# Kernel tuning notes

Hardware: AMD Instinct MI355X
Metric: run time of the kernel (lower is better)

Reference implementation:

```python
"""Hybrid streaming-encoder trunk: DEPTH post-norm (DeepNorm) residual layers, each with
(1) a parallel-head-group token mixer (GLA chunked gated linear attention group + short
gated depthwise-conv group) sharing one combined input projection and one output
projection, and (2) a PEER product-key single-neuron expert channel mixer. Both sub-layers
are modulated per sequence by a conditioning vector c through adaLN shift/scale/gate.
All token mixing is chunk-causal with CHUNK = 64.

Inputs:  x (BATCH, SEQ, D_MODEL) float32, c (BATCH, D_MODEL) float32, per-layer weights
         stacked on a leading DEPTH axis.
Output:  (BATCH, SEQ, D_MODEL).
"""
import jax, jax.numpy as jnp
from jax import lax
import numpy as np

D_MODEL = 2048
BATCH = 8
SEQ = 2048
DEPTH = 4

CHUNK = 64
MIX_WIDTH = D_MODEL
GLA_WIDTH = D_MODEL // 2
GLA_HEADS = 4
GLA_KEY_WIDTH = GLA_WIDTH // 2
GLA_DK = GLA_KEY_WIDTH // GLA_HEADS
GLA_DV = GLA_WIDTH // GLA_HEADS
GLA_GATE_RANK = 16
GLA_GATE_TAU = 16.0
CONV_WIDTH = MIX_WIDTH - GLA_WIDTH
CONV_K = 3
IN_PROJ_WIDTH = 2 * GLA_KEY_WIDTH + 2 * GLA_WIDTH + GLA_GATE_RANK + 3 * CONV_WIDTH
PEER_HEADS = 8
N_KEYS = 128
N_EXPERTS = N_KEYS * N_KEYS
PEER_TOPK = 16
PEER_QDIM = 256
PEER_HALF = PEER_QDIM // 2
PEER_TOKEN_BLOCK = 128
DEEPNORM_ALPHA = (2.0 * DEPTH) ** 0.25
DEEPNORM_BETA = (8.0 * DEPTH) ** -0.25
EPS = 1e-5


def layer_norm(x, g, b):
    xf = x.astype(jnp.float32)
    mu = jnp.mean(xf, axis=-1, keepdims=True)
    var = jnp.mean(jnp.square(xf - mu), axis=-1, keepdims=True)
    y = (xf - mu) * lax.rsqrt(var + EPS) * g.astype(jnp.float32) + b.astype(jnp.float32)
    return y.astype(x.dtype)


def rms_norm(x, g):
    xf = x.astype(jnp.float32)
    y = xf * lax.rsqrt(jnp.mean(jnp.square(xf), axis=-1, keepdims=True) + EPS) * g.astype(jnp.float32)
    return y.astype(x.dtype)


def gla_chunk_state(q, k, v, a_lr, w_gate2, b_gate):
    """Gated linear attention with low-rank data-dependent decay.
    State S (H, DK, DV): S <- diag(alpha_t) S + k_t v_t^T. Frames of chunk c read the state
    at the end of chunk c (own chunk + all earlier frames): o_i = q_i^T S_c.
    q, k: (B,S,GLA_KEY_WIDTH); v: (B,S,GLA_WIDTH); a_lr: (B,S,RANK). Returns (B,S,H,DV) f32."""
    bsz, seq, _ = q.shape
    nc = seq // CHUNK
    f32 = jnp.float32
    qf = q.astype(f32).reshape(bsz, nc, CHUNK, GLA_HEADS, GLA_DK) * (GLA_DK ** -0.5)
    kf = k.astype(f32).reshape(bsz, nc, CHUNK, GLA_HEADS, GLA_DK)
    vf = v.astype(f32).reshape(bsz, nc, CHUNK, GLA_HEADS, GLA_DV)
    gate_logit = jnp.einsum('bsr,rk->bsk', a_lr.astype(f32), w_gate2.astype(f32)) + b_gate.astype(f32)
    log_a = (jax.nn.log_sigmoid(gate_logit) / GLA_GATE_TAU).reshape(bsz, nc, CHUNK, GLA_HEADS, GLA_DK)
    cum = jnp.cumsum(log_a, axis=2)
    total = cum[:, :, -1]
    k_dec = kf * jnp.exp(total[:, :, None] - cum)

    def step(state, xs):
        dec, kc, vc, qc = xs
        state = jnp.exp(dec)[..., None] * state + jnp.einsum('blhk,blhv->bhkv', kc, vc)
        return state, jnp.einsum('blhk,bhkv->blhv', qc, state)

    xs = (jnp.moveaxis(total, 1, 0), jnp.moveaxis(k_dec, 1, 0),
          jnp.moveaxis(vf, 1, 0), jnp.moveaxis(qf, 1, 0))
    init = jnp.zeros((bsz, GLA_HEADS, GLA_DK, GLA_DV), f32)
    _, o = lax.scan(step, init, xs)
    return jnp.moveaxis(o, 0, 1).reshape(bsz, seq, GLA_HEADS, GLA_DV)


def token_mixer(h, w_in, w_gate2, b_gate, gla_norm_g, conv_w, conv_norm_g, w_out):
    """Parallel head groups: GLA group (4 heads, 1024 wide) + short gated conv group
    (1024 depthwise channels). One combined input projection, one output projection."""
    bsz, seq, _ = h.shape
    proj = jnp.einsum('bsd,de->bse', h, w_in)
    widths = [GLA_KEY_WIDTH, GLA_KEY_WIDTH, GLA_WIDTH, GLA_WIDTH, GLA_GATE_RANK,
              CONV_WIDTH, CONV_WIDTH, CONV_WIDTH]
    split_at = np.cumsum(widths)[:-1].tolist()
    q, k, v, r, a_lr, cb, cc, ch = jnp.split(proj, split_at, axis=-1)

    o = gla_chunk_state(q, k, v, a_lr, w_gate2, b_gate).astype(h.dtype)
    o = rms_norm(o, gla_norm_g) * jax.nn.silu(r.reshape(bsz, seq, GLA_HEADS, GLA_DV))
    y_gla = o.reshape(bsz, seq, GLA_WIDTH)

    u = cc * ch
    up = jnp.pad(u, ((0, 0), (CONV_K - 1, 0), (0, 0)))
    conv = conv_w[0] * up[:, :-2] + conv_w[1] * up[:, 1:-1] + conv_w[2] * up[:, 2:]
    y_conv = rms_norm(cb * conv, conv_norm_g)

    y = jnp.concatenate([y_gla, y_conv], axis=-1)
    return jnp.einsum('bse,ed->bsd', y, w_out)


def peer_ffn(h, wq, keys, u_tab, v_tab):
    """PEER: 8 retrieval heads, product keys (2 x N_KEYS sub-keys per head), top-16 per
    half -> 256 candidates -> top-16, softmax gates; expert e adds g_e * v_e * gelu(u_e . x)."""
    bsz, seq, dm = h.shape
    t = bsz * seq
    xt = h.reshape(t, dm)
    q = jnp.einsum('td,de->te', xt, wq).reshape(t, PEER_HEADS, 2, PEER_HALF)
    s = jnp.einsum('thpd,hpnd->thpn', q, keys).astype(jnp.float32)
    sv, si = lax.top_k(s, PEER_TOPK)
    cand = sv[:, :, 0, :, None] + sv[:, :, 1, None, :]
    cv, ci = lax.top_k(cand.reshape(t, PEER_HEADS, PEER_TOPK * PEER_TOPK), PEER_TOPK)
    e1 = jnp.take_along_axis(si[:, :, 0], ci // PEER_TOPK, axis=-1)
    e2 = jnp.take_along_axis(si[:, :, 1], ci % PEER_TOPK, axis=-1)
    experts = e1 * N_KEYS + e2
    gates = jax.nn.softmax(cv, axis=-1).astype(h.dtype)

    nb = t // PEER_TOKEN_BLOCK

    def block(args):
        xb, eb, gb = args
        a = jnp.einsum('thkd,td->thk', u_tab[eb], xb)
        return jnp.einsum('thk,thkd->td', gb * jax.nn.gelu(a), v_tab[eb])

    y = lax.map(block, (xt.reshape(nb, PEER_TOKEN_BLOCK, dm),
                        experts.reshape(nb, PEER_TOKEN_BLOCK, PEER_HEADS, PEER_TOPK),
                        gates.reshape(nb, PEER_TOKEN_BLOCK, PEER_HEADS, PEER_TOPK)))
    return y.reshape(bsz, seq, dm)


def setup_inputs(seed: int = 0) -> dict:
    key = jax.random.key(seed)
    ks = jax.random.split(key, 20)
    nrm = lambda k, shape, s: jax.random.normal(k, shape, jnp.float32) * s
    L, D = DEPTH, D_MODEL
    return {
        "x": nrm(ks[0], (BATCH, SEQ, D), 1.0),
        "c": nrm(ks[1], (BATCH, D), 1.0),
        "ada_w": nrm(ks[2], (L, D, 6 * D), 0.2 * D ** -0.5),
        "ada_b": nrm(ks[3], (L, 6 * D), 0.01),
        "w_in": nrm(ks[4], (L, D, IN_PROJ_WIDTH), D ** -0.5),
        "w_gate2": nrm(ks[5], (L, GLA_GATE_RANK, GLA_KEY_WIDTH), GLA_GATE_RANK ** -0.5),
        "b_gate": nrm(ks[6], (L, GLA_KEY_WIDTH), 0.1),
        "gla_norm_g": 1.0 + nrm(ks[7], (L, GLA_DV), 0.02),
        "conv_w": nrm(ks[8], (L, CONV_K, CONV_WIDTH), CONV_K ** -0.5),
        "conv_norm_g": 1.0 + nrm(ks[9], (L, CONV_WIDTH), 0.02),
        "w_out": nrm(ks[10], (L, MIX_WIDTH, D), DEEPNORM_BETA * MIX_WIDTH ** -0.5),
        "ln1_g": 1.0 + nrm(ks[11], (L, D), 0.02),
        "ln1_b": nrm(ks[12], (L, D), 0.02),
        "peer_wq": nrm(ks[13], (L, D, PEER_HEADS * PEER_QDIM), D ** -0.5),
        "peer_keys": nrm(ks[14], (L, PEER_HEADS, 2, N_KEYS, PEER_HALF), PEER_HALF ** -0.5),
        "peer_u": nrm(ks[15], (L, N_EXPERTS, D), D ** -0.5),
        "peer_v": nrm(ks[16], (L, N_EXPERTS, D), DEEPNORM_BETA * PEER_HEADS ** -0.5),
        "ln2_g": 1.0 + nrm(ks[17], (L, D), 0.02),
        "ln2_b": nrm(ks[18], (L, D), 0.02),
    }


def reference(x, c, ada_w, ada_b, w_in, w_gate2, b_gate, gla_norm_g, conv_w, conv_norm_g,
              w_out, ln1_g, ln1_b, peer_wq, peer_keys, peer_u, peer_v, ln2_g, ln2_b):
    c_act = jax.nn.silu(c)
    for l in range(DEPTH):
        mod = jnp.einsum('bd,de->be', c_act, ada_w[l]) + ada_b[l]
        sh1, sc1, g1, sh2, sc2, g2 = jnp.split(mod[:, None, :], 6, axis=-1)
        h = x * (1.0 + sc1) + sh1
        mix = token_mixer(h, w_in[l], w_gate2[l], b_gate[l], gla_norm_g[l], conv_w[l],
                          conv_norm_g[l], w_out[l])
        x = layer_norm(DEEPNORM_ALPHA * x + (1.0 + g1) * mix, ln1_g[l], ln1_b[l])
        h = x * (1.0 + sc2) + sh2
        ffn = peer_ffn(h, peer_wq[l], peer_keys[l], peer_u[l], peer_v[l])
        x = layer_norm(DEEPNORM_ALPHA * x + (1.0 + g2) * ffn, ln2_g[l], ln2_b[l])
    return x
```

## Files before the change

kernel.hip:

```cpp
#include <hip/hip_runtime.h>
#include <cstdio>
#include <cstdint>
namespace pg8 {
#define PG8_LAS __attribute__((address_space(3)))
typedef unsigned short bf16_t;
typedef short bf16x8 __attribute__((ext_vector_type(8)));
typedef float f32x4 __attribute__((ext_vector_type(4)));
typedef unsigned u32x4 __attribute__((ext_vector_type(4)));
constexpr int BM = 256, BK = 64, HALF = 128, HTB = HALF * BK * 2  , STAGE_BYTES = 8 * HTB, NXCD = 8, WGM = 8;

__host__ __device__ __forceinline__ int lds_byte(int r, int c) { const int st = (r >> 4) * 2 + (c >> 5), rr = r & 15, cc = c & 31, ob = rr * 64 + cc * 2; return st * 1024 + (ob ^ (((ob >> 9) & 1) << 5)); }
__host__ __device__ __forceinline__ void stage_rc(int b, int& R, int& C) { const int st = b / 1024, sb = b % 1024, swz = sb ^ (((sb >> 9) & 1) << 5); R = (st >> 1) * 16 + swz / 64; C = (st & 1) * 32 + (swz % 64) / 2; }
__host__ __device__ __forceinline__ int perm32(int rho) { const int n = rho >> 4, i = rho & 15; return 8 * (i >> 2) + 4 * n + (i & 3); }

struct Unit { int pm, pn; };
struct Gemm { const bf16_t* A; const bf16_t* Bt; int M, N, K; };

struct StaticOrder {
    int nM, nN, nwg, G, c;
    __host__ __device__ void init(int M, int N, int G_, int c_) { nM = M / BM; nN = N / BM; nwg = nM * nN; G = G_; c = c_; }
    __host__ __device__ bool next(int i, Unit& u) const {
        const long L = (long)i * G + c; if (L >= nwg) return false;
        int wgid = (int)L; { const int q = nwg / NXCD, r = nwg % NXCD, xcd = wgid % NXCD, off = wgid / NXCD; wgid = (xcd < r ? xcd * (q + 1) : r * (q + 1) + (xcd - r) * q) + off; }
        const int nig = WGM * nN, gid = wgid / nig, fm = gid * WGM, gsz = (nM - fm) < WGM ? (nM - fm) : WGM;
        u.pm = fm + ((wgid % nig) % gsz); u.pn = (wgid % nig) / gsz; return true;
    }
    __device__ __forceinline__ void a_ready(const Unit&) const {}
    __device__ __forceinline__ void done(const Unit&) const {}
};
typedef __bf16 bf16x2_t __attribute__((ext_vector_type(2)));
__device__ __forceinline__ unsigned cvt_pk_bf16(float lo, float hi) { bf16x2_t r; r.x = (__bf16)lo; r.y = (__bf16)hi; return __builtin_bit_cast(unsigned, r); }
struct EpiBf16P {
    static constexpr bool PERM = true, AFTER_DRAIN = false;
    bf16_t* O; int ldc;
    __device__ __forceinline__ void operator()(const f32x4 (&acc)[2][2][4][2], const Unit& u, int wr, int wc, int fr, int fq) const {
        const int row0 = u.pm * BM + wr * 64 + fr, col0 = u.pn * BM + wc * 32 + 8 * fq;
#pragma unroll
        for (int ai = 0; ai < 2; ++ai)
#pragma unroll
            for (int m = 0; m < 4; ++m) { bf16_t* rowp = O + (size_t)(row0 + ai * HALF + m * 16) * ldc + col0;
#pragma unroll
                for (int bj = 0; bj < 2; ++bj) { const f32x4 v0 = acc[ai][bj][m][0], v1 = acc[ai][bj][m][1];
                    u32x4 w; w.x = cvt_pk_bf16(v0[0], v0[1]); w.y = cvt_pk_bf16(v0[2], v0[3]); w.z = cvt_pk_bf16(v1[0], v1[1]); w.w = cvt_pk_bf16(v1[2], v1[3]);
                    *(u32x4*)(rowp + bj * HALF) = w; } }
    }
};
struct EpiResid {
    static constexpr bool PERM = false, AFTER_DRAIN = false;
    float* Z; const float* X; const float* gate; float alpha;
    __device__ __forceinline__ void operator()(const f32x4 (&acc)[2][2][4][2], const Unit& u, int wr, int wc, int fr, int fq) const {
        const int row0 = u.pm * BM + wr * 64 + fr, col0 = u.pn * BM + wc * 32 + 4 * fq;
        const float* gb = gate + (size_t)(u.pm >> 3) * (6 * 2048) + col0;
        f32x4 gv[2][2];
#pragma unroll
        for (int bj = 0; bj < 2; ++bj)
#pragma unroll
            for (int n = 0; n < 2; ++n) gv[bj][n] = *(const f32x4*)(gb + bj * HALF + n * 16) + 1.0f;
#pragma unroll
        for (int ai = 0; ai < 2; ++ai)
#pragma unroll
            for (int m = 0; m < 4; ++m) { const size_t off = (size_t)(row0 + ai * HALF + m * 16) * 2048 + col0;
#pragma unroll
                for (int bj = 0; bj < 2; ++bj)
#pragma unroll
                    for (int n = 0; n < 2; ++n) { const f32x4 xv = *(const f32x4*)(X + off + bj * HALF + n * 16);
                        *(f32x4*)(Z + off + bj * HALF + n * 16) = xv * alpha + gv[bj][n] * acc[ai][bj][m][n]; }
                asm volatile("" ::: "memory"); }
    }
};
template <class Epi, class Sched, bool ALIGN_EPI = false, bool SP2 = false>
__device__ __forceinline__ void gemm_phase(PG8_LAS unsigned char* lds, const Gemm g, const Sched& S, const Epi& E, const int tid_in) {
    const int tid = tid_in, wid = __builtin_amdgcn_readfirstlane(tid >> 6), lane = tid & 63, wr = wid >> 2, wc = wid & 3, fr = lane & 15, fq = lane >> 4;
    const int K = g.K, nt = K / BK;
    unsigned voffA[2], voffB[2];
#pragma unroll
    for (int i = 0; i < 2; ++i) { int R, C; stage_rc(tid * 16 + i * 8192, R, C); const int Rb = Epi::PERM ? ((R & ~31) + perm32(R & 31)) : R;
        voffA[i] = (unsigned)(R * K + C) * 2u; voffB[i] = (unsigned)(Rb * K + C) * 2u; }
    const size_t kstep = (size_t)(BK * 2);
    const size_t hstep = (size_t)HALF * K * 2;
    const size_t tstep = 2 * hstep;
    const unsigned ldsw = (unsigned)wid * 1024u;
    const int aoff = lds_byte(wr * 64 + fr, fq * 8), boff = lds_byte(wc * 32 + fr, fq * 8);
#define PG8_SA(b, h) (((b) * 2 + (h)) * HTB)
#define PG8_SB(b, h) ((4 + (b) * 2 + (h)) * HTB)
#define PG8_STAGE(bufoff, gbase, voff) do { _Pragma("unroll") for (int _i = 0; _i < 2; ++_i) \
        __builtin_amdgcn_global_load_lds((const unsigned*)((const char*)(gbase) + (voff)[_i]), (PG8_LAS unsigned*)(lds + (bufoff) + ldsw + _i * 8192), 16, 0, 0); } while (0)
#define PG8_LDA(dst, b, h) do { _Pragma("unroll") for (int m = 0; m < 4; ++m) _Pragma("unroll") for (int k = 0; k < 2; ++k) dst[m][k] = *(const PG8_LAS bf16x8*)(lds + PG8_SA(b, h) + aoff + m * 2048 + k * 1024); } while (0)
#define PG8_LDB(dst, b, h) do { _Pragma("unroll") for (int n = 0; n < 2; ++n) _Pragma("unroll") for (int k = 0; k < 2; ++k) dst[n][k] = *(const PG8_LAS bf16x8*)(lds + PG8_SB(b, h) + boff + n * 2048 + k * 1024); } while (0)
#define PG8_MMA(ai, bj, At, Bt) do { __builtin_amdgcn_s_setprio(1); _Pragma("unroll") for (int m = 0; m < 4; ++m) _Pragma("unroll") for (int n = 0; n < 2; ++n) _Pragma("unroll") for (int k = 0; k < 2; ++k) \
        acc[ai][bj][m][n] = __builtin_amdgcn_mfma_f32_16x16x32_bf16(Bt[n][k], At[m][k], acc[ai][bj][m][n], 0, 0, 0); __builtin_amdgcn_s_setprio(0); } while (0)
#define PG8_WAIT_V(n) asm volatile("s_waitcnt vmcnt(" #n ")" ::: "memory")
#define PG8_WAIT_L(n) asm volatile("s_waitcnt lgkmcnt(" #n ")" ::: "memory")
#define PG8_BAR __builtin_amdgcn_s_barrier()
#define PG8_SCHED __builtin_amdgcn_sched_barrier(0)
    Unit cur, nxt; int ui = 0;
    if (!S.next(0, cur)) return;
    f32x4 acc[2][2][4][2];
#pragma unroll
    for (int a = 0; a < 2; ++a)
#pragma unroll
        for (int b = 0; b < 2; ++b)
#pragma unroll
            for (int m = 0; m < 4; ++m)
#pragma unroll
                for (int n = 0; n < 2; ++n) acc[a][b][m][n] = (f32x4){0.f, 0.f, 0.f, 0.f};
    bf16x8 At[4][2], B0[2][2], B1[2][2];
    const char* cA = (const char*)g.A + (size_t)cur.pm * tstep; const char* cB = (const char*)g.Bt + (size_t)cur.pn * tstep;
    S.a_ready(cur);
    if constexpr (SP2) {
        PG8_STAGE(PG8_SB(0, 0), cB, voffB); PG8_STAGE(PG8_SB(0, 1), cB + hstep, voffB); PG8_STAGE(PG8_SA(0, 0), cA, voffA); PG8_STAGE(PG8_SA(0, 1), cA + hstep, voffA);
        if (wr == 1) PG8_BAR;
        PG8_WAIT_V(2); PG8_BAR;
        PG8_STAGE(PG8_SB(1, 0), cB + kstep, voffB); PG8_STAGE(PG8_SA(1, 0), cA + kstep, voffA); PG8_STAGE(PG8_SB(1, 1), cB + hstep + kstep, voffB);
        PG8_WAIT_V(6); PG8_BAR;
    } else {
        PG8_STAGE(PG8_SB(0, 0), cB, voffB); PG8_STAGE(PG8_SA(0, 0), cA, voffA); PG8_STAGE(PG8_SB(0, 1), cB + hstep, voffB); PG8_STAGE(PG8_SA(0, 1), cA + hstep, voffA);
        if (wr == 1) PG8_BAR;
        PG8_WAIT_V(4); PG8_BAR;
        PG8_STAGE(PG8_SB(1, 0), cB + kstep, voffB); PG8_STAGE(PG8_SA(1, 0), cA + kstep, voffA); PG8_STAGE(PG8_SB(1, 1), cB + hstep + kstep, voffB);
        PG8_WAIT_V(6); PG8_BAR;
    }
    for (;;) {
        const bool has_next = S.next(ui + 1, nxt);
        const char* nA = has_next ? (const char*)g.A + (size_t)nxt.pm * tstep : cA; const char* nB = has_next ? (const char*)g.Bt + (size_t)nxt.pn * tstep : cB;
        for (int t = 0; t < nt; t += 2) {
            const bool last = (t == nt - 2);
            const char* a1 = cA + (size_t)(t + 1) * kstep;
            const char* a2 = last ? nA : cA + (size_t)(t + 2) * kstep; const char* b2 = last ? nB : cB + (size_t)(t + 2) * kstep;
            const char* a3 = a2 + kstep; const char* b3 = b2 + kstep;
            if (last && has_next) S.a_ready(nxt);
            if constexpr (SP2) {
            PG8_LDB(B0, 0, 0); PG8_LDB(B1, 0, 1); PG8_SCHED; PG8_LDA(At, 0, 0); PG8_STAGE(PG8_SA(1, 1), a1 + hstep, voffA);
            PG8_WAIT_V(8); PG8_WAIT_L(0); PG8_BAR; PG8_MMA(0, 0, At, B0); PG8_MMA(0, 1, At, B1); PG8_BAR; PG8_SCHED;
            PG8_LDA(At, 0, 1); PG8_STAGE(PG8_SB(0, 0), b2, voffB); PG8_STAGE(PG8_SB(0, 1), b2 + hstep, voffB); PG8_STAGE(PG8_SA(0, 0), a2, voffA);
            PG8_WAIT_V(8); PG8_WAIT_L(0); PG8_BAR; PG8_MMA(1, 0, At, B0); PG8_MMA(1, 1, At, B1); PG8_BAR; PG8_SCHED;
            PG8_LDB(B0, 1, 0); PG8_LDB(B1, 1, 1); PG8_SCHED; PG8_LDA(At, 1, 0); PG8_STAGE(PG8_SA(0, 1), a2 + hstep, voffA);
            PG8_WAIT_V(8); PG8_WAIT_L(0); PG8_BAR; PG8_MMA(0, 0, At, B0); PG8_MMA(0, 1, At, B1); PG8_BAR; PG8_SCHED;
            PG8_LDA(At, 1, 1); PG8_STAGE(PG8_SB(1, 0), b3, voffB); PG8_STAGE(PG8_SB(1, 1), b3 + hstep, voffB); PG8_STAGE(PG8_SA(1, 0), a3, voffA);
            PG8_WAIT_V(8); PG8_WAIT_L(0); PG8_BAR; PG8_MMA(1, 0, At, B0); PG8_MMA(1, 1, At, B1); PG8_BAR; PG8_SCHED;
            } else {
            PG8_LDB(B0, 0, 0); PG8_SCHED; PG8_LDA(At, 0, 0); PG8_STAGE(PG8_SA(1, 1), a1 + hstep, voffA);
            PG8_WAIT_L(8); PG8_BAR; PG8_WAIT_L(0); PG8_MMA(0, 0, At, B0); PG8_BAR; PG8_SCHED;
            PG8_LDB(B1, 0, 1); PG8_STAGE(PG8_SB(0, 0), b2, voffB);
            PG8_BAR; PG8_WAIT_L(0); PG8_MMA(0, 1, At, B1); PG8_BAR;
            PG8_LDA(At, 0, 1); PG8_STAGE(PG8_SA(0, 0), a2, voffA);
            PG8_BAR; PG8_WAIT_L(0); PG8_MMA(1, 0, At, B0); PG8_BAR; PG8_SCHED;
            PG8_STAGE(PG8_SB(0, 1), b2 + hstep, voffB);
            PG8_WAIT_V(6); PG8_BAR; PG8_MMA(1, 1, At, B1); PG8_BAR;
            PG8_LDB(B0, 1, 0); PG8_SCHED; PG8_LDA(At, 1, 0); PG8_STAGE(PG8_SA(0, 1), a2 + hstep, voffA);
            PG8_WAIT_L(8); PG8_BAR; PG8_WAIT_L(0); PG8_MMA(0, 0, At, B0); PG8_BAR; PG8_SCHED;
            PG8_LDB(B1, 1, 1); PG8_STAGE(PG8_SB(1, 0), b3, voffB);
            PG8_BAR; PG8_WAIT_L(0); PG8_MMA(0, 1, At, B1); PG8_BAR;
            PG8_LDA(At, 1, 1); PG8_STAGE(PG8_SA(1, 0), a3, voffA);
            PG8_BAR; PG8_WAIT_L(0); PG8_MMA(1, 0, At, B0); PG8_BAR; PG8_SCHED;
            PG8_STAGE(PG8_SB(1, 1), b3 + hstep, voffB);
            PG8_WAIT_V(6); PG8_BAR; PG8_MMA(1, 1, At, B1); PG8_BAR;
            }
        }
        if constexpr (ALIGN_EPI) { if (wr == 0) PG8_BAR; }
        if constexpr (!Epi::AFTER_DRAIN) { E(acc, cur, wr, wc, fr, fq); S.done(cur); }
        if (!has_next) break;
#pragma unroll
        for (int a = 0; a < 2; ++a)
#pragma unroll
            for (int b = 0; b < 2; ++b)
#pragma unroll
                for (int m = 0; m < 4; ++m)
#pragma unroll
                    for (int n = 0; n < 2; ++n) acc[a][b][m][n] = (f32x4){0.f, 0.f, 0.f, 0.f};
        cur = nxt; cA = nA; cB = nB; ++ui;
        if constexpr (ALIGN_EPI) { if (wr == 1) PG8_BAR; }
    }
    PG8_WAIT_V(0);
    if constexpr (!ALIGN_EPI) { if (wr == 0) PG8_BAR; }
    PG8_BAR;
    if constexpr (Epi::AFTER_DRAIN) { E.fused(acc, cur, wr, wc, fr, fq, lds, wid, lane); S.done(cur); }
#undef PG8_SA
#undef PG8_SB
#undef PG8_STAGE
#undef PG8_LDA
#undef PG8_LDB
#undef PG8_MMA
#undef PG8_WAIT_V
#undef PG8_WAIT_L
#undef PG8_BAR
#undef PG8_SCHED
}
}
#define XB_TMO      128
#define XB_XCNT(j)  (256  + 64 * (j))
#define XB_XSUB(j)  (1280 + 64 * (j))
#define XB_XGEN(j)  (2304 + 64 * (j))
#define XB_TOP      3328
#define XB_TOPGEN   3392
#define XCD_BAR_WORDS 3456
#define XB_SPIN_CAP (1u << 18)
#define LAS __attribute__((address_space(3)))

__device__ __forceinline__ unsigned xb_ld(unsigned* p)              { return __hip_atomic_load(p, __ATOMIC_RELAXED, __HIP_MEMORY_SCOPE_AGENT); }
__device__ __forceinline__ unsigned xb_add(unsigned* p, unsigned v) { return __hip_atomic_fetch_add(p, v, __ATOMIC_RELAXED, __HIP_MEMORY_SCOPE_AGENT); }
__device__ __forceinline__ unsigned xb_xcc_id() { return (unsigned)__builtin_amdgcn_s_getreg((3 << 11) | 20) & 0xFu; }
#define XB_SPIN(cond, bar) do { unsigned _sp = 0; while (cond) { __builtin_amdgcn_s_sleep(1); \
    if ((++_sp & 255u) == 0u) { if (xb_ld(&(bar)[XB_TMO])) break; if (_sp > XB_SPIN_CAP) { atomicAdd(&(bar)[XB_TMO], 1u); break; } } } } while (0)

struct XcdBarrier {
    unsigned* bar; unsigned x;
    volatile LAS unsigned* st;
};

__device__ __forceinline__ XcdBarrier xcd_barrier_post(unsigned* bar, volatile LAS unsigned* st) {
    XcdBarrier b; b.bar = bar; b.x = xb_xcc_id(); b.st = st;
    if (threadIdx.x == 0) (void)xb_add(&bar[XB_XCNT(b.x)], 1u);
    return b;
}
__device__ __forceinline__ void xcd_barrier_complete(unsigned* bar, unsigned x, unsigned& nloc, unsigned& nx) {
    const unsigned G = gridDim.x * gridDim.y * gridDim.z;
    unsigned sum, cnt, mine, sp = 0u;
    for (;;) {
        sum = 0u; cnt = 0u; mine = 0u;
#pragma unroll
        for (unsigned j = 0; j < 16; ++j) { const unsigned c = xb_ld(&bar[XB_XCNT(j)]); sum += c; cnt += (c > 0u) ? 1u : 0u; mine = (j == x) ? c : mine; }
        if (sum == G) break;
        __builtin_amdgcn_s_sleep(1);
        if ((++sp & 255u) == 0u) { if (xb_ld(&bar[XB_TMO])) break; if (sp > XB_SPIN_CAP) { atomicAdd(&bar[XB_TMO], 1u); break; } }
    }
    nloc = mine > 0u ? mine : 1u; nx = cnt > 0u ? cnt : 1u;
}

__device__ __forceinline__ void xcd_barrier(const XcdBarrier& b) {
    asm volatile("s_waitcnt vmcnt(0)" ::: "memory");
    __syncthreads();
    if (threadIdx.x == 0) {
        unsigned* bar = b.bar;
        __builtin_amdgcn_s_waitcnt(0);
        unsigned nloc = b.st[0], nx = b.st[1];
        if (nloc == 0u) { xcd_barrier_complete(bar, b.x, nloc, nx); b.st[0] = nloc; b.st[1] = nx; }
        const unsigned old = xb_add(&bar[XB_XSUB(b.x)], 1u);
        const unsigned gen = old / nloc;
        if (old + 1u == (gen + 1u) * nloc) {
            __builtin_amdgcn_fence(__ATOMIC_RELEASE, "agent");
            asm volatile("s_waitcnt vmcnt(0)" ::: "memory");
            const unsigned og = xb_add(&bar[XB_TOP], 1u);
            const unsigned tg = og / nx;
            if (og + 1u == (tg + 1u) * nx) xb_add(&bar[XB_TOPGEN], 1u);
            else XB_SPIN(xb_ld(&bar[XB_TOPGEN]) == tg, bar);
            __builtin_amdgcn_fence(__ATOMIC_ACQUIRE, "agent");
            xb_add(&bar[XB_XGEN(b.x)], 1u);
            asm volatile("s_waitcnt vmcnt(0)" ::: "memory");
        } else {
            XB_SPIN(xb_ld(&bar[XB_XGEN(b.x)]) == gen, bar);
            __builtin_amdgcn_fence(__ATOMIC_ACQUIRE, "agent");
            asm volatile("s_waitcnt vmcnt(0)" ::: "memory");
        }
    }
    __syncthreads();
}
constexpr int D = 2048, NB = 8, SEQ = 2048, NL = 4, T = NB * SEQ;
constexpr int NCH = SEQ / 64, NCHUNK = T / 64;
constexpr int GKW = 512, RANK = 16;
constexpr int INW = 6160, NP = 6144;
constexpr int NE = 16384;
constexpr float ALPHA = 1.6817928305074290f, EPS = 1e-5f;
constexpr int PQ = 0, PK = 512, PV = 1024, PR = 2048, PCB = 3072, PCC = 4096, PCH = 5120;
constexpr int NWAVES = 8, NTHREADS = 512;
constexpr int NPHASES = 2 + 7 * NL;

constexpr size_t MiB = 1u << 20;
constexpr size_t WS_CTL = 0, CTL_ZERO_BYTES = 1 * MiB;
constexpr size_t WS_MOD = 1 * MiB, WS_PART = 3 * MiB, WS_KEYS = 15 * MiB, WS_DTOT = 17 * MiB, WS_WIN = 18 * MiB, WS_WOUT = 115 * MiB, WS_WQ = 147 * MiB;
constexpr size_t WS_UT = 179 * MiB, WS_VT = 435 * MiB, WS_H = 691 * MiB, WS_PROJ = 755 * MiB, WS_E = 947 * MiB, WS_OGLA = 979 * MiB, WS_Y = 1043 * MiB;
constexpr size_t WS_Z = 1107 * MiB, WS_X1 = 1235 * MiB, WS_X = 1363 * MiB, WS_Q = 1491 * MiB, WS_H2 = 1555 * MiB, WS_HQ8 = 1619 * MiB, WS_END = 1651 * MiB;
constexpr size_t WS_SU = 17 * MiB + 512 * 1024, WS_SV = 17 * MiB + 768 * 1024, WS_HSC = 2 * MiB + 640 * 1024;
static_assert(WS_WIN + (size_t)NL * INW * D * 2 <= WS_WOUT && WS_PART + (size_t)NL * 8 * NB * 6 * D * 4 <= WS_KEYS && WS_MOD + (size_t)NL * NB * 6 * D * 4 <= WS_PART, "ws map");
constexpr int CW_BAR = 4096;

constexpr int RING_OFF = 0, RING_BYTES = 131072, LDSCTL_OFF = RING_BYTES, LDS_BYTES = 147456;

#define GAS __attribute__((address_space(1)))
typedef unsigned short bf16;
typedef unsigned v4u __attribute__((ext_vector_type(4)));
typedef unsigned v2u __attribute__((ext_vector_type(2)));
typedef float f32x4 __attribute__((ext_vector_type(4)));
typedef float f32x16 __attribute__((ext_vector_type(16)));
typedef short bf16x8 __attribute__((ext_vector_type(8)));
typedef __bf16 bf16x2v __attribute__((ext_vector_type(2)));
#define LDS_WAIT() asm volatile("s_waitcnt lgkmcnt(0)" ::: "memory")

__device__ __forceinline__ unsigned pk2(float lo, float hi) { return pg8::cvt_pk_bf16(lo, hi); }
__device__ __forceinline__ float dot2bf(unsigned w, unsigned x, float acc) { return __builtin_amdgcn_fdot2_f32_bf16(__builtin_bit_cast(bf16x2v, w), __builtin_bit_cast(bf16x2v, x), acc, false); }
__device__ __forceinline__ float bflo(unsigned u) { return __uint_as_float(u << 16); }
__device__ __forceinline__ float bfhi(unsigned u) { return __uint_as_float(u & 0xffff0000u); }
__device__ __forceinline__ float silu_f(float x) { return x / (1.0f + __expf(-x)); }
__device__ __forceinline__ float logsigmoid_f(float x) { return fminf(x, 0.0f) - log1pf(__expf(-fabsf(x))); }
__device__ __forceinline__ float gelu_tanh_f(float x) { const float u = 0.7978845608028654f * (x + 0.044715f * x * x * x); return 0.5f * x * (1.0f + tanhf(u)); }
__device__ __forceinline__ float wave_sum(float v) {
#pragma unroll
    for (int o = 1; o < 64; o <<= 1) v += __shfl_xor(v, o);
    return v;
}

struct Args { const float* in[19]; float* out; unsigned char* ws; int ph_lo, ph_hi; };

__device__ __forceinline__ void transpose_item(const float* W, int ldw, int col0, bf16* WTrows, int k0, int nvalid, LAS float* scr, int lane) {
    const int n = lane & 31;
#pragma unroll 8
    for (int i = 0; i < 32; ++i) { const int kk = 2 * i + (lane >> 5); scr[kk * 33 + n] = (n < nvalid) ? W[(size_t)(k0 + kk) * ldw + col0 + n] : 0.f; }
    LDS_WAIT(); asm volatile("" ::: "memory");
    const int c = lane & 7;
#pragma unroll
    for (int j = 0; j < 4; ++j) { const int nn = (lane >> 3) + 8 * j; const LAS float* s = scr + (8 * c) * 33 + nn;
        v4u o; o.x = pk2(s[0 * 33], s[1 * 33]); o.y = pk2(s[2 * 33], s[3 * 33]); o.z = pk2(s[4 * 33], s[5 * 33]); o.w = pk2(s[6 * 33], s[7 * 33]);
        if (nn < nvalid) *(v4u*)(WTrows + (size_t)nn * D + k0 + 8 * c) = o; }
    LDS_WAIT(); asm volatile("" ::: "memory");
}
__device__ __forceinline__ void cvt_stream(const float* src, bf16* dst, size_t n4, size_t i0, size_t stride) {
    for (size_t i = i0; i < n4; i += stride) { const f32x4 v = ((const f32x4*)src)[i]; v2u o; o.x = pk2(v.x, v.y); o.y = pk2(v.z, v.w); ((v2u*)dst)[i] = o; }
}
__device__ __forceinline__ void ph_prologue_a(const Args& a, LAS unsigned char* lds, int tid, int lane, int wave, int bx, int G) {
    const int gw = bx * NWAVES + wave, NGW = G * NWAVES;
    LAS float* cact = (LAS float*)lds;
    for (int i = tid; i < NB * D; i += NTHREADS) { const int b = i / D, d = i % D; cact[d * 8 + b] = silu_f(a.in[1][i]); }
    __syncthreads();
    float* part = (float*)(a.ws + WS_PART);
    for (int it = gw; it < NL * 8 * 48; it += NGW) {
        const int cg = it % 48, dr = (it / 48) % 8, l = it / 384;
        f32x4 acc[8];
#pragma unroll
        for (int b = 0; b < 8; ++b) acc[b] = (f32x4){0.f, 0.f, 0.f, 0.f};
        const float* w = a.in[2] + ((size_t)l * D + dr * 256) * (6 * D) + cg * 256 + lane * 4;
#pragma unroll 4
        for (int d = 0; d < 256; ++d) {
            const f32x4 wv = *(const f32x4*)(w + (size_t)d * (6 * D));
            const f32x4 c0 = *(const LAS f32x4*)(cact + (dr * 256 + d) * 8), c1 = *(const LAS f32x4*)(cact + (dr * 256 + d) * 8 + 4);
            acc[0] += wv * c0.x; acc[1] += wv * c0.y; acc[2] += wv * c0.z; acc[3] += wv * c0.w;
            acc[4] += wv * c1.x; acc[5] += wv * c1.y; acc[6] += wv * c1.z; acc[7] += wv * c1.w;
        }
#pragma unroll
        for (int b = 0; b < 8; ++b) *(f32x4*)(part + (((size_t)l * 8 + dr) * NB + b) * (6 * D) + cg * 256 + lane * 4) = acc[b];
    }
    __syncthreads();
    LAS float* scr = (LAS float*)(lds + wave * 8448);
    bf16* winT = (bf16*)(a.ws + WS_WIN); bf16* woutT = (bf16*)(a.ws + WS_WOUT); bf16* wqT = (bf16*)(a.ws + WS_WQ);
    constexpr int IPL = 6144 + 32 + 2048 + 2048;
    for (int it = gw; it < NL * IPL; it += NGW) {
        const int l = it / IPL; int r = it % IPL;
        if (r < 6144) { const int nb = r % 192, kb = r / 192, n0 = nb * 32;
            transpose_item(a.in[4] + (size_t)l * D * INW, INW, n0 < 3072 ? n0 : n0 + 16, winT + ((size_t)l * INW + n0) * D, kb * 64, 32, scr, lane); continue; }
        r -= 6144;
        if (r < 32) { transpose_item(a.in[4] + (size_t)l * D * INW, INW, 3072, winT + ((size_t)l * INW + NP) * D, r * 64, 16, scr, lane); continue; }
        r -= 32;
        if (r < 2048) { const int nb = r % 64, kb = r / 64; transpose_item(a.in[10] + (size_t)l * D * D, D, nb * 32, woutT + ((size_t)l * D + nb * 32) * D, kb * 64, 32, scr, lane); continue; }
        r -= 2048;
        { const int nb = r % 64, kb = r / 64; transpose_item(a.in[13] + (size_t)l * D * D, D, nb * 32, wqT + ((size_t)l * D + nb * 32) * D, kb * 64, 32, scr, lane); }
    }
    const size_t i0 = (size_t)bx * NTHREADS + tid, stride = (size_t)G * NTHREADS;
    cvt_stream(a.in[14], (bf16*)(a.ws + WS_KEYS), (size_t)NL * 8 * 2 * 128 * 128 / 4, i0, stride);
    for (int row = gw; row < 2 * NL * NE; row += NGW) {
        const int tbl = row / (NL * NE), r = row % (NL * NE);
        const float* src = (tbl ? a.in[16] : a.in[15]) + (size_t)r * D;
        f32x4 v[8]; float mx = 0.f;
#pragma unroll
        for (int c8 = 0; c8 < 8; ++c8) { v[c8] = *(const f32x4*)(src + (c8 * 64 + lane) * 4); mx = fmaxf(mx, fmaxf(fmaxf(fabsf(v[c8].x), fabsf(v[c8].y)), fmaxf(fabsf(v[c8].z), fabsf(v[c8].w)))); }
#pragma unroll
        for (int o = 1; o < 64; o <<= 1) mx = fmaxf(mx, __shfl_xor(mx, o));
        const float inv = mx > 0.f ? 127.0f / mx : 0.f; const int off = tbl ? 128 : 0;
        unsigned dw[8];
#pragma unroll
        for (int c8 = 0; c8 < 8; ++c8) { const int q0 = (int)__builtin_rintf(v[c8].x * inv) + off, q1 = (int)__builtin_rintf(v[c8].y * inv) + off, q2 = (int)__builtin_rintf(v[c8].z * inv) + off, q3 = (int)__builtin_rintf(v[c8].w * inv) + off;
            dw[c8] = (unsigned)(q0 & 255) | ((unsigned)(q1 & 255) << 8) | ((unsigned)(q2 & 255) << 16) | ((unsigned)(q3 & 255) << 24); }
        unsigned char* dst = a.ws + (tbl ? WS_VT : WS_UT) + (size_t)r * D;
        *(v4u*)(dst + lane * 16) = (v4u){dw[0], dw[1], dw[2], dw[3]}; *(v4u*)(dst + (64 + lane) * 16) = (v4u){dw[4], dw[5], dw[6], dw[7]};
        if (lane == 0) ((float*)(a.ws + (tbl ? WS_SV : WS_SU)))[r] = mx * (1.0f / 127.0f);
    }
}

__device__ __forceinline__ void ln_tail(const float (&z)[32], int t, int lane, const float* g, const float* bta, float* xout, const float* sh, const float* sc, bf16* hout, unsigned char* q8, float* q8s) {
    float s = 0.f;
#pragma unroll
    for (int i = 0; i < 32; ++i) s += z[i];
    const float mu = wave_sum(s) * (1.0f / D);
    float q = 0.f;
#pragma unroll
    for (int i = 0; i < 32; ++i) { const float d = z[i] - mu; q += d * d; }
    const float rs = rsqrtf(wave_sum(q) * (1.0f / D) + EPS);
    float hv[32]; float mx = 0.f;
#pragma unroll
    for (int c = 0; c < 8; ++c) { const int col = (c * 64 + lane) * 4;
        const f32x4 g0 = *(const f32x4*)(g + col), b0 = *(const f32x4*)(bta + col);
        f32x4 x0;
        x0.x = (z[c * 4 + 0] - mu) * rs * g0.x + b0.x; x0.y = (z[c * 4 + 1] - mu) * rs * g0.y + b0.y; x0.z = (z[c * 4 + 2] - mu) * rs * g0.z + b0.z; x0.w = (z[c * 4 + 3] - mu) * rs * g0.w + b0.w;
        if (xout) *(f32x4*)(xout + (size_t)t * D + col) = x0;
        if (hout) { const f32x4 s0 = *(const f32x4*)(sc + col), h0 = *(const f32x4*)(sh + col);
            hv[c * 4] = x0.x * (1.f + s0.x) + h0.x; hv[c * 4 + 1] = x0.y * (1.f + s0.y) + h0.y; hv[c * 4 + 2] = x0.z * (1.f + s0.z) + h0.z; hv[c * 4 + 3] = x0.w * (1.f + s0.w) + h0.w;
            v2u o; o.x = pk2(hv[c * 4], hv[c * 4 + 1]); o.y = pk2(hv[c * 4 + 2], hv[c * 4 + 3]);
            *(v2u*)(hout + (size_t)t * D + col) = o;
            if (q8) {
                hv[c * 4] = bflo(o.x); hv[c * 4 + 1] = bfhi(o.x); hv[c * 4 + 2] = bflo(o.y); hv[c * 4 + 3] = bfhi(o.y);
                mx = fmaxf(mx, fmaxf(fmaxf(fabsf(hv[c * 4]), fabsf(hv[c * 4 + 1])), fmaxf(fabsf(hv[c * 4 + 2]), fabsf(hv[c * 4 + 3])))); } }
    }
    if (q8) {
#pragma unroll
        for (int o = 1; o < 64; o <<= 1) mx = fmaxf(mx, __shfl_xor(mx, o));
        const float inv = mx > 0.f ? 127.0f / mx : 0.f;
        unsigned dw[8];
#pragma unroll
        for (int c = 0; c < 8; ++c) { const int q0 = (int)__builtin_rintf(hv[c * 4] * inv), q1 = (int)__builtin_rintf(hv[c * 4 + 1] * inv), q2 = (int)__builtin_rintf(hv[c * 4 + 2] * inv), q3 = (int)__builtin_rintf(hv[c * 4 + 3] * inv);
            dw[c] = (unsigned)(q0 & 255) | ((unsigned)(q1 & 255) << 8) | ((unsigned)(q2 & 255) << 16) | ((unsigned)(q3 & 255) << 24); }
        unsigned char* dst = q8 + (size_t)t * D;
        *(v4u*)(dst + lane * 16) = (v4u){dw[0], dw[1], dw[2], dw[3]}; *(v4u*)(dst + (64 + lane) * 16) = (v4u){dw[4], dw[5], dw[6], dw[7]};
        if (lane == 0) q8s[t] = mx * (1.0f / 127.0f);
    }
}

__device__ __forceinline__ void ph_prologue_b(const Args& a, LAS unsigned char* lds, int tid, int lane, int wave, int bx, int G) {
    const float* part = (const float*)(a.ws + WS_PART); float* mod = (float*)(a.ws + WS_MOD);
    for (int i = bx * NTHREADS + tid; i < NL * NB * 6 * D / 4; i += G * NTHREADS) {
        const int idx = i * 4, e = idx % (6 * D), b = (idx / (6 * D)) % NB, l = idx / (6 * D * NB);
        f32x4 s = *(const f32x4*)(a.in[3] + l * 6 * D + e);
#pragma unroll
        for (int dr = 0; dr < 8; ++dr) s += *(const f32x4*)(part + (((size_t)l * 8 + dr) * NB + b) * (6 * D) + e);
        *(f32x4*)(mod + idx) = s;
    }
    LAS float* msh = (LAS float*)lds;
    bf16* hbuf = (bf16*)(a.ws + WS_H);
    for (int ch = bx; ch < NCHUNK; ch += G) {
        const int b = ch / NCH;
        for (int i = tid; i < 1024; i += NTHREADS) { const int e = i * 4;
            f32x4 s = *(const f32x4*)(a.in[3] + e);
#pragma unroll
            for (int dr = 0; dr < 8; ++dr) s += *(const f32x4*)(part + (((size_t)0 * 8 + dr) * NB + b) * (6 * D) + e);
            *(LAS f32x4*)(msh + e) = s; }
        __syncthreads();
        for (int i = 0; i < 8; ++i) { const int t = ch * 64 + wave * 8 + i;
#pragma unroll
            for (int c = 0; c < 4; ++c) { const int col = (c * 64 + lane) * 8;
                const f32x4 x0 = *(const f32x4*)(a.in[0] + (size_t)t * D + col), x1 = *(const f32x4*)(a.in[0] + (size_t)t * D + col + 4);
                const f32x4 h0 = *(const LAS f32x4*)(msh + col), h1 = *(const LAS f32x4*)(msh + col + 4), s0 = *(const LAS f32x4*)(msh + 2048 + col), s1 = *(const LAS f32x4*)(msh + 2048 + col + 4);
                v4u o; o.x = pk2(x0.x * (1.f + s0.x) + h0.x, x0.y * (1.f + s0.y) + h0.y); o.y = pk2(x0.z * (1.f + s0.z) + h0.z, x0.w * (1.f + s0.w) + h0.w);
                o.z = pk2(x1.x * (1.f + s1.x) + h1.x, x1.y * (1.f + s1.y) + h1.y); o.w = pk2(x1.z * (1.f + s1.z) + h1.z, x1.w * (1.f + s1.w) + h1.w);
                *(v4u*)(hbuf + (size_t)t * D + col) = o; } }
        __syncthreads();
    }
}

__device__ __forceinline__ void gate_prep(const Args& a, int l, LAS unsigned char* lds, int tid, int lane, int wave, int ch) {
    const bf16* hbuf = (const bf16*)(a.ws + WS_H); const bf16* waT = (const bf16*)(a.ws + WS_WIN) + ((size_t)l * INW + NP) * D;
    float* Ebuf = (float*)(a.ws + WS_E); float* dtot = (float*)(a.ws + WS_DTOT);
    const int t0 = ch * 64, l15 = lane & 15, lq = lane >> 4, mt = wave & 3, kh = wave >> 2;
    f32x4 acc = (f32x4){0.f, 0.f, 0.f, 0.f};
    const bf16* hA = hbuf + (size_t)(t0 + 16 * mt + l15) * D + kh * 1024 + 8 * lq;
    const bf16* wB = waT + (size_t)l15 * D + kh * 1024 + 8 * lq;
#pragma unroll 8
    for (int ks = 0; ks < 32; ++ks) { const bf16x8 av = *(const bf16x8*)(hA + 32 * ks), bv = *(const bf16x8*)(wB + 32 * ks); acc = __builtin_amdgcn_mfma_f32_16x16x32_bf16(av, bv, acc, 0, 0, 0); }
    LAS float* alr = (LAS float*)lds;
#pragma unroll
    for (int r = 0; r < 4; ++r) alr[(kh * 64 + 16 * mt + 4 * lq + r) * 16 + l15] = acc[r];
    __syncthreads();
    const int col = tid;
    float wg[16];
#pragma unroll
    for (int r = 0; r < 16; ++r) wg[r] = a.in[5][((size_t)l * RANK + r) * GKW + col];
    const float bgc = a.in[6][l * GKW + col];
    float tot = 0.f;
    for (int j = 0; j < 64; ++j) { float lg = bgc;
#pragma unroll
        for (int r4 = 0; r4 < 4; ++r4) { const f32x4 p = *(const LAS f32x4*)(alr + j * 16 + r4 * 4), q = *(const LAS f32x4*)(alr + (64 + j) * 16 + r4 * 4);
            lg += (p.x + q.x) * wg[r4 * 4] + (p.y + q.y) * wg[r4 * 4 + 1] + (p.z + q.z) * wg[r4 * 4 + 2] + (p.w + q.w) * wg[r4 * 4 + 3]; }
        tot += logsigmoid_f(lg) * (1.0f / 16.0f); }
    float run = 0.f;
    for (int j = 0; j < 64; ++j) { float lg = bgc;
#pragma unroll
        for (int r4 = 0; r4 < 4; ++r4) { const f32x4 p = *(const LAS f32x4*)(alr + j * 16 + r4 * 4), q = *(const LAS f32x4*)(alr + (64 + j) * 16 + r4 * 4);
            lg += (p.x + q.x) * wg[r4 * 4] + (p.y + q.y) * wg[r4 * 4 + 1] + (p.z + q.z) * wg[r4 * 4 + 2] + (p.w + q.w) * wg[r4 * 4 + 3]; }
        run += logsigmoid_f(lg) * (1.0f / 16.0f);
        Ebuf[(size_t)(t0 + j) * GKW + col] = __expf(tot - run); }
    dtot[(size_t)ch * GKW + col] = __expf(tot);
    __syncthreads();
}

__device__ __forceinline__ void gla_unit(const Args& a, LAS unsigned char* lds, int tid, int lane, int wave, int un) {
    const bf16* proj = (const bf16*)(a.ws + WS_PROJ); const float* Ebuf = (const float*)(a.ws + WS_E); const float* dtot = (const float*)(a.ws + WS_DTOT); float* ogla = (float*)(a.ws + WS_OGLA);
    const int dvs = un & 7, hh = (un >> 3) & 3, b = un >> 5;
    LAS bf16* kdT = (LAS bf16*)lds;
    LAS bf16* vT = (LAS bf16*)(lds + 18432);
    LAS bf16* ST = (LAS bf16*)(lds + 18432 + 4608);
    const int l15 = lane & 15, lq = lane >> 4, jl = tid >> 3, d16 = (tid & 7) * 16, dv4 = (tid & 7) * 4, jt = (wave & 3) * 16, dvt = (wave >> 2) * 16;
    f32x4 S0 = (f32x4){0.f, 0.f, 0.f, 0.f}, S1 = (f32x4){0.f, 0.f, 0.f, 0.f};
    v4u kn0[2], kn1[2]; f32x4 en0[4], en1[4]; v2u vn0, vn1; bf16x8 qn0[4], qn1[4], qc[4]; f32x4 dn0, dn1, dc;
#define GLA_LOAD(c, kn, en, vn, qn, dn) do { const int t0c = b * SEQ + (c) * 64; const bf16* pr = proj + (size_t)(t0c + jl) * NP; \
        kn[0] = *(const v4u*)(pr + PK + hh * 128 + d16); kn[1] = *(const v4u*)(pr + PK + hh * 128 + d16 + 8); \
        _Pragma("unroll") for (int i_ = 0; i_ < 4; ++i_) en[i_] = *(const f32x4*)(Ebuf + (size_t)(t0c + jl) * GKW + hh * 128 + d16 + 4 * i_); \
        vn = *(const v2u*)(pr + PV + hh * 256 + dvs * 32 + dv4); \
        _Pragma("unroll") for (int ks_ = 0; ks_ < 4; ++ks_) qn[ks_] = *(const bf16x8*)(proj + (size_t)(t0c + jt + l15) * NP + PQ + hh * 128 + 32 * ks_ + 8 * lq); \
        dn = *(const f32x4*)(dtot + (size_t)(b * NCH + (c)) * GKW + hh * 128 + 16 * wave + 4 * lq); } while (0)
#define GLA_PREP(kn, en, vn, qn, dn) do { \
        _Pragma("unroll") for (int i_ = 0; i_ < 16; ++i_) { const unsigned w_ = kn[i_ >> 3][(i_ & 7) >> 1]; const float kf_ = (i_ & 1) ? bfhi(w_) : bflo(w_); \
            kdT[(d16 + i_) * 72 + jl] = (bf16)(pk2(kf_ * en[i_ >> 2][i_ & 3], 0.f) & 0xffffu); } \
        _Pragma("unroll") for (int i_ = 0; i_ < 4; ++i_) { const unsigned w_ = vn[i_ >> 1]; vT[(dv4 + i_) * 72 + jl] = (bf16)((i_ & 1) ? (w_ >> 16) : (w_ & 0xffffu)); } \
        _Pragma("unroll") for (int ks_ = 0; ks_ < 4; ++ks_) qc[ks_] = qn[ks_]; \
        dc = dn; } while (0)
#define GLA_BODY(c) do { \
        S0 = S0 * dc; S1 = S1 * dc; \
        _Pragma("unroll") for (int ks = 0; ks < 2; ++ks) { \
            const bf16x8 A_ = *(const LAS bf16x8*)(kdT + (16 * wave + l15) * 72 + 32 * ks + 8 * lq); \
            const bf16x8 B0_ = *(const LAS bf16x8*)(vT + l15 * 72 + 32 * ks + 8 * lq), B1_ = *(const LAS bf16x8*)(vT + (16 + l15) * 72 + 32 * ks + 8 * lq); \
            S0 = __builtin_amdgcn_mfma_f32_16x16x32_bf16(A_, B0_, S0, 0, 0, 0); S1 = __builtin_amdgcn_mfma_f32_16x16x32_bf16(A_, B1_, S1, 0, 0, 0); } \
        { v2u w0_, w1_; w0_.x = pk2(S0.x, S0.y); w0_.y = pk2(S0.z, S0.w); w1_.x = pk2(S1.x, S1.y); w1_.y = pk2(S1.z, S1.w); \
          *(LAS v2u*)(ST + l15 * 136 + 16 * wave + 4 * lq) = w0_; *(LAS v2u*)(ST + (16 + l15) * 136 + 16 * wave + 4 * lq) = w1_; } \
        __syncthreads(); \
        f32x4 O_ = (f32x4){0.f, 0.f, 0.f, 0.f}; \
        _Pragma("unroll") for (int ks = 0; ks < 4; ++ks) { const bf16x8 A_ = *(const LAS bf16x8*)(ST + (dvt + l15) * 136 + 32 * ks + 8 * lq); O_ = __builtin_amdgcn_mfma_f32_16x16x32_bf16(A_, qc[ks], O_, 0, 0, 0); } \
        *(f32x4*)(ogla + (size_t)(b * SEQ + (c) * 64 + jt + l15) * 1024 + hh * 256 + dvs * 32 + dvt + 4 * lq) = O_ * 0.08838834764831845f; } while (0)
    GLA_LOAD(0, kn0, en0, vn0, qn0, dn0); GLA_LOAD(1, kn1, en1, vn1, qn1, dn1);
    GLA_PREP(kn0, en0, vn0, qn0, dn0);
    __syncthreads();
    for (int c = 0; c < NCH; c += 2) {
        if (c + 2 < NCH) GLA_LOAD(c + 2, kn0, en0, vn0, qn0, dn0);
        GLA_BODY(c);
        GLA_PREP(kn1, en1, vn1, qn1, dn1);
        __syncthreads();
        if (c + 3 < NCH) GLA_LOAD(c + 3, kn1, en1, vn1, qn1, dn1);
        GLA_BODY(c + 1);
        if (c + 2 < NCH) GLA_PREP(kn0, en0, vn0, qn0, dn0);
        __syncthreads();
    }
#undef GLA_BODY
#undef GLA_LOAD
#undef GLA_PREP
}

__device__ __forceinline__ void unpack16(const v4u& p0, const v4u& p1, float (&o)[16]) {
#pragma unroll
    for (int j = 0; j < 4; ++j) { o[2 * j] = bflo(p0[j]); o[2 * j + 1] = bfhi(p0[j]); o[8 + 2 * j] = bflo(p1[j]); o[8 + 2 * j + 1] = bfhi(p1[j]); }
}
__device__ __forceinline__ void mixpost_chunk(const Args& a, int l, int lane, int wave, int ch) {
    const bf16* proj = (const bf16*)(a.ws + WS_PROJ); const float* ogla = (const float*)(a.ws + WS_OGLA); bf16* ybuf = (bf16*)(a.ws + WS_Y);
    const int c0 = 16 * lane, tfirst = ch * 64 + wave * 8, sfirst = tfirst % SEQ;
    float gn[16], cw0[16], cw1[16], cw2[16], cn[16], u1[16], u2[16];
#pragma unroll
    for (int i = 0; i < 16; ++i) { gn[i] = a.in[7][l * 256 + ((c0 + i) & 255)]; cw0[i] = a.in[8][(size_t)l * 3072 + c0 + i]; cw1[i] = a.in[8][(size_t)l * 3072 + 1024 + c0 + i];
        cw2[i] = a.in[8][(size_t)l * 3072 + 2048 + c0 + i]; cn[i] = a.in[9][l * 1024 + c0 + i]; u1[i] = 0.f; u2[i] = 0.f; }
    if (sfirst >= 2) {
        float cc[16], chh[16];
        { const bf16* pr = proj + (size_t)(tfirst - 2) * NP; unpack16(*(const v4u*)(pr + PCC + c0), *(const v4u*)(pr + PCC + c0 + 8), cc); unpack16(*(const v4u*)(pr + PCH + c0), *(const v4u*)(pr + PCH + c0 + 8), chh); }
#pragma unroll
        for (int i = 0; i < 16; ++i) u2[i] = cc[i] * chh[i];
        { const bf16* pr = proj + (size_t)(tfirst - 1) * NP; unpack16(*(const v4u*)(pr + PCC + c0), *(const v4u*)(pr + PCC + c0 + 8), cc); unpack16(*(const v4u*)(pr + PCH + c0), *(const v4u*)(pr + PCH + c0 + 8), chh); }
#pragma unroll
        for (int i = 0; i < 16; ++i) u1[i] = cc[i] * chh[i];
    }
#pragma unroll 2
    for (int it = 0; it < 8; ++it) { const int t = tfirst + it; const bf16* pr = proj + (size_t)t * NP;
        float o[16], r[16], cb[16], cc[16], chh[16];
#pragma unroll
        for (int j = 0; j < 4; ++j) { const f32x4 v = *(const f32x4*)(ogla + (size_t)t * 1024 + c0 + 4 * j); o[4 * j] = v.x; o[4 * j + 1] = v.y; o[4 * j + 2] = v.z; o[4 * j + 3] = v.w; }
        unpack16(*(const v4u*)(pr + PR + c0), *(const v4u*)(pr + PR + c0 + 8), r);
        unpack16(*(const v4u*)(pr + PCB + c0), *(const v4u*)(pr + PCB + c0 + 8), cb);
        unpack16(*(const v4u*)(pr + PCC + c0), *(const v4u*)(pr + PCC + c0 + 8), cc);
        unpack16(*(const v4u*)(pr + PCH + c0), *(const v4u*)(pr + PCH + c0 + 8), chh);
        float ss = 0.f;
#pragma unroll
        for (int i = 0; i < 16; ++i) ss += o[i] * o[i];
        ss += __shfl_xor(ss, 1); ss += __shfl_xor(ss, 2); ss += __shfl_xor(ss, 4); ss += __shfl_xor(ss, 8);
        const float rg = rsqrtf(ss * (1.0f / 256.f) + EPS);
        float val[16]; float s2 = 0.f;
#pragma unroll
        for (int i = 0; i < 16; ++i) { const float u0 = cc[i] * chh[i]; val[i] = cb[i] * (cw0[i] * u2[i] + cw1[i] * u1[i] + cw2[i] * u0); s2 += val[i] * val[i]; u2[i] = u1[i]; u1[i] = u0; }
        const float rc = rsqrtf(wave_sum(s2) * (1.0f / 1024.f) + EPS);
        v4u y0, y1, y2, y3;
#pragma unroll
        for (int j = 0; j < 4; ++j) {
            y0[j] = pk2(o[2 * j] * rg * gn[2 * j] * silu_f(r[2 * j]), o[2 * j + 1] * rg * gn[2 * j + 1] * silu_f(r[2 * j + 1]));
            y1[j] = pk2(o[8 + 2 * j] * rg * gn[8 + 2 * j] * silu_f(r[8 + 2 * j]), o[9 + 2 * j] * rg * gn[9 + 2 * j] * silu_f(r[9 + 2 * j]));
            y2[j] = pk2(val[2 * j] * rc * cn[2 * j], val[2 * j + 1] * rc * cn[2 * j + 1]);
            y3[j] = pk2(val[8 + 2 * j] * rc * cn[8 + 2 * j], val[9 + 2 * j] * rc * cn[9 + 2 * j]); }
        bf16* yr = ybuf + (size_t)t * D;
        *(v4u*)(yr + c0) = y0; *(v4u*)(yr + c0 + 8) = y1; *(v4u*)(yr + 1024 + c0) = y2; *(v4u*)(yr + 1024 + c0 + 8) = y3;
    }
}

__device__ __forceinline__ void ln1_chunk(const Args& a, int l, int lane, int wave, int ch) {
    const float* zbuf = (const float*)(a.ws + WS_Z); const float* mod = (const float*)(a.ws + WS_MOD);
    const int b = ch / NCH; const float* mb = mod + ((size_t)l * NB + b) * 6 * D;
#pragma unroll 2
    for (int it = 0; it < 8; ++it) { const int t = ch * 64 + wave * 8 + it;
        float z[32];
#pragma unroll
        for (int c = 0; c < 8; ++c) { const f32x4 v0 = *(const f32x4*)(zbuf + (size_t)t * D + (c * 64 + lane) * 4); z[c * 4] = v0.x; z[c * 4 + 1] = v0.y; z[c * 4 + 2] = v0.z; z[c * 4 + 3] = v0.w; }
        ln_tail(z, t, lane, a.in[11] + (size_t)l * D, a.in[12] + (size_t)l * D, (float*)(a.ws + WS_X1), mb + 3 * D, mb + 4 * D, (bf16*)(a.ws + WS_H2), a.ws + WS_HQ8, (float*)(a.ws + WS_HSC));
    }
}

template <int N> __device__ __forceinline__ void bitonic_sort_desc(float (&v)[N]) {
#pragma unroll
    for (int k = 2; k <= N; k <<= 1)
#pragma unroll
        for (int j = k >> 1; j > 0; j >>= 1)
#pragma unroll
            for (int i = 0; i < N; ++i) { const int p = i ^ j; if (p > i) { const bool desc = ((i & k) == 0); const float x = v[i], y = v[p]; const float mx = fmaxf(x, y), mn = fminf(x, y); v[i] = desc ? mx : mn; v[p] = desc ? mn : mx; } }
}
__device__ __forceinline__ void merge_top16(float (&x)[16], const float (&y)[16]) {
#pragma unroll
    for (int i = 0; i < 16; ++i) x[i] = fmaxf(x[i], y[15 - i]);
#pragma unroll
    for (int j = 8; j > 0; j >>= 1)
#pragma unroll
        for (int i = 0; i < 16; ++i) { const int p = i ^ j; if (p > i) { const float u = x[i], w = x[p]; x[i] = fmaxf(u, w); x[p] = fminf(u, w); } }
}
__device__ __forceinline__ void ce_desc(float& ka, int& pa, float& kb, int& pb) { const bool sw = kb > ka; const float k0 = sw ? kb : ka, k1 = sw ? ka : kb; const int p0 = sw ? pb : pa, p1 = sw ? pa : pb; ka = k0; pa = p0; kb = k1; pb = p1; }
__device__ __forceinline__ void bitonic_sort_desc_kp(float (&k)[16], int (&p)[16]) {
#pragma unroll
    for (int kk = 2; kk <= 16; kk <<= 1)
#pragma unroll
        for (int j = kk >> 1; j > 0; j >>= 1)
#pragma unroll
            for (int i = 0; i < 16; ++i) { const int q = i ^ j; if (q > i) { if ((i & kk) == 0) ce_desc(k[i], p[i], k[q], p[q]); else ce_desc(k[q], p[q], k[i], p[i]); } }
}
__device__ __forceinline__ void merge_top16_kp(float (&k)[16], int (&p)[16], const float (&k2)[16], const int (&p2)[16]) {
#pragma unroll
    for (int i = 0; i < 16; ++i) { const bool sw = k2[15 - i] > k[i]; k[i] = sw ? k2[15 - i] : k[i]; p[i] = sw ? p2[15 - i] : p[i]; }
#pragma unroll
    for (int j = 8; j > 0; j >>= 1)
#pragma unroll
        for (int i = 0; i < 16; ++i) { const int q = i ^ j; if (q > i) ce_desc(k[i], p[i], k[q], p[q]); }
}
__device__ constexpr int cand_i(int s) { return s < 16 ? 0 : s < 24 ? 1 : s < 29 ? 2 : s < 33 ? 3 : s < 36 ? 4 : s < 38 ? 5 : s < 40 ? 6 : s < 42 ? 7 : s < 50 ? s - 34 : -1; }
__device__ constexpr int cand_j(int s) { return s < 16 ? s : s < 24 ? s - 16 : s < 29 ? s - 24 : s < 33 ? s - 29 : s < 36 ? s - 33 : s < 38 ? s - 36 : s < 40 ? s - 38 : s < 42 ? s - 40 : s < 50 ? 0 : -1; }

__device__ __forceinline__ void peer_retrieve(const Args& a, int l, LAS unsigned char* lds, int lane, int wave, int ch) {
    const bf16* qbuf = (const bf16*)(a.ws + WS_Q); const bf16* keys = (const bf16*)(a.ws + WS_KEYS) + ((size_t)(l * 8 + wave) * 2) * 128 * 128;
    LAS int* eg_e = (LAS int*)lds; LAS float* eg_g = (LAS float*)(lds + 32768);
    const int l31 = lane & 31, l5 = lane >> 5, h = wave, t0 = ch * 64;
    for (int tt = 0; tt < 2; ++tt) {
        float sv[2][16];
#pragma unroll
        for (int p = 0; p < 2; ++p) {
            f32x16 acc[4];
#pragma unroll
            for (int nt = 0; nt < 4; ++nt)
#pragma unroll
                for (int r = 0; r < 16; ++r) acc[nt][r] = 0.f;
            const bf16* qp = qbuf + (size_t)(t0 + 32 * tt + l31) * D + h * 256 + p * 128 + 8 * l5;
            const bf16* kp = keys + (size_t)(p * 128 + l31) * 128 + 8 * l5;
#pragma unroll 2
            for (int ks = 0; ks < 8; ++ks) { const bf16x8 bq = *(const bf16x8*)(qp + 16 * ks);
#pragma unroll
                for (int nt = 0; nt < 4; ++nt) { const bf16x8 ak = *(const bf16x8*)(kp + (size_t)(32 * nt) * 128 + 16 * ks); acc[nt] = __builtin_amdgcn_mfma_f32_32x32x16_bf16(ak, bq, acc[nt], 0, 0, 0); } }
            float v[4][16];
#pragma unroll
            for (int nt = 0; nt < 4; ++nt)
#pragma unroll
                for (int r = 0; r < 16; ++r) { const unsigned idx = 32u * nt + (r & 3) + 8u * (r >> 2) + 4u * l5; v[nt][r] = __uint_as_float((__float_as_uint(acc[nt][r]) & 0xffffff80u) | idx); }
#pragma unroll
            for (int nt = 0; nt < 4; ++nt) bitonic_sort_desc<16>(v[nt]);
            merge_top16(v[0], v[1]); merge_top16(v[2], v[3]); merge_top16(v[0], v[2]);
            float o[16];
#pragma unroll
            for (int i = 0; i < 16; ++i) o[i] = __shfl_xor(v[0][i], 32);
            merge_top16(v[0], o);
#pragma unroll
            for (int i = 0; i < 16; ++i) sv[p][i] = v[0][i];
        }
        LAS unsigned char* idxb = (LAS unsigned char*)(lds + 69632) + wave * 2048 + lane * 32;
        { v4u w0, w1;
#pragma unroll
          for (int q4 = 0; q4 < 4; ++q4) {
              w0[q4] = (__float_as_uint(sv[0][4 * q4]) & 127u) | ((__float_as_uint(sv[0][4 * q4 + 1]) & 127u) << 8) | ((__float_as_uint(sv[0][4 * q4 + 2]) & 127u) << 16) | ((__float_as_uint(sv[0][4 * q4 + 3]) & 127u) << 24);
              w1[q4] = (__float_as_uint(sv[1][4 * q4]) & 127u) | ((__float_as_uint(sv[1][4 * q4 + 1]) & 127u) << 8) | ((__float_as_uint(sv[1][4 * q4 + 2]) & 127u) << 16) | ((__float_as_uint(sv[1][4 * q4 + 3]) & 127u) << 24); }
          *(LAS v4u*)(idxb) = w0; *(LAS v4u*)(idxb + 16) = w1; }
        float ck[4][16];
#pragma unroll
        for (int s = 0; s < 64; ++s) {
            if (cand_i(s) >= 0) { const unsigned b0 = __float_as_uint(sv[0][cand_i(s) < 0 ? 0 : cand_i(s)]), b1 = __float_as_uint(sv[1][cand_j(s) < 0 ? 0 : cand_j(s)]);
                const float sum = __uint_as_float(b0 & 0xffffff80u) + __uint_as_float(b1 & 0xffffff80u);
                ck[s >> 4][s & 15] = __uint_as_float((__float_as_uint(sum) & 0xffffff00u) | (unsigned)((cand_i(s) < 0 ? 0 : cand_i(s)) * 16 + (cand_j(s) < 0 ? 0 : cand_j(s)))); }
            else ck[s >> 4][s & 15] = -3.0e38f; }
        bitonic_sort_desc<16>(ck[1]); bitonic_sort_desc<16>(ck[2]);
        merge_top16(ck[0], ck[1]); merge_top16(ck[2], ck[3]); merge_top16(ck[0], ck[2]);
        LDS_WAIT(); asm volatile("" ::: "memory");
        float ex[16]; int ce[16]; float den = 0.f;
        const float cmax = __uint_as_float(__float_as_uint(ck[0][0]) & 0xffffff00u);
#pragma unroll
        for (int i = 0; i < 16; ++i) { const unsigned bits = __float_as_uint(ck[0][i]); ex[i] = __expf(__uint_as_float(bits & 0xffffff00u) - cmax); den += ex[i];
            ce[i] = (int)idxb[(bits >> 4) & 15u] * 128 + (int)idxb[16 + (bits & 15u)]; }
        const float inv = 1.0f / den;
        if (l5 == 0) {
            const int base = (32 * tt + l31) * 128 + h * 16;
#pragma unroll
            for (int i4 = 0; i4 < 4; ++i4) { *(LAS v4u*)(eg_e + base + 4 * i4) = (v4u){(unsigned)ce[4 * i4], (unsigned)ce[4 * i4 + 1], (unsigned)ce[4 * i4 + 2], (unsigned)ce[4 * i4 + 3]};
                *(LAS f32x4*)(eg_g + base + 4 * i4) = (f32x4){ex[4 * i4] * inv, ex[4 * i4 + 1] * inv, ex[4 * i4 + 2] * inv, ex[4 * i4 + 3] * inv}; }
        }
        LDS_WAIT(); asm volatile("" ::: "memory");
    }
}

typedef unsigned char uc4 __attribute__((ext_vector_type(4)));
constexpr int NSLICE = 16, SLICE_SHIFT = 10;
__device__ __forceinline__ int sdot4i(unsigned w, unsigned x, int acc) { return __builtin_amdgcn_sdot4((int)w, (int)x, acc, false); }
__device__ __forceinline__ void fma_ub4(unsigned w, float s, float& y0, float& y1, float& y2, float& y3) { const uc4 b = __builtin_bit_cast(uc4, w); y0 += s * (float)b.x; y1 += s * (float)b.y; y2 += s * (float)b.z; y3 += s * (float)b.w; }
__device__ __forceinline__ void peer_tail(const Args& a, int l, int t, int lane, const float* Yrow, const float* mb, const float* mbn, bool last) {
    const float* x1buf = (const float*)(a.ws + WS_X1);
    float z[32];
#pragma unroll
    for (int c = 0; c < 2; ++c)
#pragma unroll
        for (int k = 0; k < 4; ++k) { const int c8 = 4 * c + k, col = (c8 * 64 + lane) * 4;
            const f32x4 yv = *(const f32x4*)(Yrow + (c * 64 + lane) * 16 + 4 * k), x0 = *(const f32x4*)(x1buf + (size_t)t * D + col), g0 = *(const f32x4*)(mb + 5 * D + col);
            z[c8 * 4] = ALPHA * x0.x + (1.f + g0.x) * yv.x; z[c8 * 4 + 1] = ALPHA * x0.y + (1.f + g0.y) * yv.y; z[c8 * 4 + 2] = ALPHA * x0.z + (1.f + g0.z) * yv.z; z[c8 * 4 + 3] = ALPHA * x0.w + (1.f + g0.w) * yv.w; }
    ln_tail(z, t, lane, a.in[17] + (size_t)l * D, a.in[18] + (size_t)l * D, last ? a.out : (float*)(a.ws + WS_X), mbn, mbn + D, last ? (bf16*)nullptr : (bf16*)(a.ws + WS_H), nullptr, nullptr);
}
template <class TT, int M> __device__ __forceinline__ void treduce16(TT (&v)[16], int lane) {
    const bool c0 = (lane & M) != 0, c1 = (lane & (2 * M)) != 0, c2 = (lane & (4 * M)) != 0;
#pragma unroll
    for (int m = 0; m < 8; ++m) { const TT keep = c0 ? v[2 * m + 1] : v[2 * m], send = c0 ? v[2 * m] : v[2 * m + 1]; v[m] = keep + __shfl_xor(send, M); }
#pragma unroll
    for (int m = 0; m < 4; ++m) { const TT keep = c1 ? v[2 * m + 1] : v[2 * m], send = c1 ? v[2 * m] : v[2 * m + 1]; v[m] = keep + __shfl_xor(send, 2 * M); }
#pragma unroll
    for (int m = 0; m < 2; ++m) { const TT keep = c2 ? v[2 * m + 1] : v[2 * m], send = c2 ? v[2 * m] : v[2 * m + 1]; v[m] = keep + __shfl_xor(send, 4 * M); }
}
__device__ __forceinline__ void peer_experts(const Args& a, int l, LAS unsigned char* lds, int lane0, int wave, int ch) {
    const float* mod = (const float*)(a.ws + WS_MOD);
    const unsigned char* ut = a.ws + WS_UT + (size_t)l * NE * D; const unsigned char* vt = a.ws + WS_VT + (size_t)l * NE * D; const unsigned char* hq8 = a.ws + WS_HQ8;
    const float* su = (const float*)(a.ws + WS_SU) + (size_t)l * NE; const float* sv = (const float*)(a.ws + WS_SV) + (size_t)l * NE; const float* hsc = (const float*)(a.ws + WS_HSC);
    float* Ybuf = (float*)(a.ws + WS_Z);
    const LAS int* eg_e = (const LAS int*)lds; LAS float* sw = (LAS float*)(lds + 32768);
    LAS int* apart = (LAS int*)(lds + 65536); LAS float* wtotl = (LAS float*)(lds + LDSCTL_OFF + 256);
    const int b = ch / NCH; const bool last = (l == NL - 1);
    const float* mb = mod + ((size_t)l * NB + b) * 6 * D; const float* mbn = mod + ((size_t)(last ? l : l + 1) * NB + b) * 6 * D;
    const int tlw = wave * 8;
    { const int lane = lane0;
#pragma unroll
      for (int i = 0; i < 16; ++i) apart[tlw * 128 + i * 64 + lane] = 0; }
    LDS_WAIT(); asm volatile("" ::: "memory");
    {
        int laneL = lane0; asm volatile("" : "+v"(laneL)); const int lane = laneL;
        const int g = lane >> 3, l7 = lane & 7;
        v4u bufA[16], bufB[16], hA, hB;
#define CU_LOAD(buf, hh_, idx_) do { const int cs_ = (idx_) >> 3, tl_ = tlw + ((idx_) & 7); const unsigned coff_ = (unsigned)(cs_ * 128 + l7 * 16); \
            hh_ = *(const v4u*)(hq8 + (size_t)(ch * 64 + tl_) * D + coff_); \
            _Pragma("unroll") for (int i_ = 0; i_ < 16; ++i_) { const unsigned e_ = (unsigned)eg_e[tl_ * 128 + 8 * i_ + g]; buf[i_] = *(const v4u*)(ut + (size_t)(e_ * 2048u + coff_)); } } while (0)
#define CU_COMP(buf, hh_, idx_) do { const int tl_ = tlw + ((idx_) & 7); int acc_[16]; \
            _Pragma("unroll") for (int i_ = 0; i_ < 16; ++i_) { int s_ = 0; _Pragma("unroll") for (int q_ = 0; q_ < 4; ++q_) s_ = sdot4i(buf[i_][q_], hh_[q_], s_); acc_[i_] = s_; } \
            treduce16<int, 1>(acc_, lane); \
            apart[tl_ * 128 + 8 * l7 + g] += acc_[0]; apart[tl_ * 128 + 8 * (8 + l7) + g] += acc_[1]; } while (0)
        CU_LOAD(bufA, hA, 0);
        for (int idx = 0; idx < 128; idx += 2) {
            CU_LOAD(bufB, hB, idx + 1);
            CU_COMP(bufA, hA, idx);
            if (idx + 2 < 128) CU_LOAD(bufA, hA, idx + 2);
            CU_COMP(bufB, hB, idx + 1);
        }
#undef CU_LOAD
#undef CU_COMP
        LDS_WAIT(); asm volatile("" ::: "memory");
        for (int it = 0; it < 8; ++it) { const int tl = tlw + it; const float shs = hsc[ch * 64 + tl];
            const int e0 = eg_e[tl * 128 + lane], e1 = eg_e[tl * 128 + 64 + lane];
            const float w0 = sw[tl * 128 + lane] * gelu_tanh_f((float)apart[tl * 128 + lane] * su[e0] * shs) * sv[e0];
            const float w1 = sw[tl * 128 + 64 + lane] * gelu_tanh_f((float)apart[tl * 128 + 64 + lane] * su[e1] * shs) * sv[e1];
            sw[tl * 128 + lane] = w0; sw[tl * 128 + 64 + lane] = w1;
            const float ws = wave_sum(w0 + w1);
            if (lane == 0) wtotl[tl] = ws; }
        LDS_WAIT(); asm volatile("" ::: "memory");
    }
    {
        int laneL = lane0; asm volatile("" : "+v"(laneL)); const int lane = laneL;
        const int g = lane >> 3, l7 = lane & 7;
        v4u bufA[16], bufB[16];
#define CV_LOAD(buf, idx_) do { const int cs_ = (idx_) >> 3, tl_ = tlw + ((idx_) & 7); const unsigned coff_ = (unsigned)(cs_ * 128 + l7 * 16); \
            _Pragma("unroll") for (int i_ = 0; i_ < 16; ++i_) { const unsigned e_ = (unsigned)eg_e[tl_ * 128 + 8 * i_ + g]; buf[i_] = *(const v4u*)(vt + (size_t)(e_ * 2048u + coff_)); } } while (0)
#define CV_COMP(buf, idx_) do { const int cs_ = (idx_) >> 3, tl_ = tlw + ((idx_) & 7); float y_[16]; \
            _Pragma("unroll") for (int q_ = 0; q_ < 16; ++q_) y_[q_] = 0.f; \
            _Pragma("unroll") for (int i_ = 0; i_ < 16; ++i_) { const float wr_ = sw[tl_ * 128 + 8 * i_ + g]; \
                _Pragma("unroll") for (int q_ = 0; q_ < 4; ++q_) fma_ub4(buf[i_][q_], wr_, y_[4 * q_], y_[4 * q_ + 1], y_[4 * q_ + 2], y_[4 * q_ + 3]); } \
            treduce16<float, 8>(y_, lane); \
            const float woff_ = 128.0f * wtotl[tl_]; float* yr_ = Ybuf + (size_t)(ch * 64 + tl_) * D + cs_ * 128 + l7 * 16 + g; \
            yr_[0] = y_[0] - woff_; yr_[8] = y_[1] - woff_; } while (0)
        CV_LOAD(bufA, 0);
        for (int idx = 0; idx < 128; idx += 2) {
            CV_LOAD(bufB, idx + 1);
            CV_COMP(bufA, idx);
            if (idx + 2 < 128) CV_LOAD(bufA, idx + 2);
            CV_COMP(bufB, idx + 1);
        }
#undef CV_LOAD
#undef CV_COMP
    }
    asm volatile("s_waitcnt vmcnt(0)" ::: "memory");
    __builtin_amdgcn_fence(__ATOMIC_ACQUIRE, "agent");
    asm volatile("s_waitcnt vmcnt(0)" ::: "memory");
    for (int it = 0; it < 8; ++it) { int laneT = lane0; asm volatile("" : "+v"(laneT)); const int t = ch * 64 + tlw + it;
        peer_tail(a, l, t, laneT, Ybuf + (size_t)t * D, mb, mbn, last); }
}

#ifndef MK_PER_PHASE
#define MK_PER_PHASE 0
#endif
__global__ void __launch_bounds__(NTHREADS, 2) mk_fwd(Args a) {
    extern __shared__ __attribute__((aligned(16))) unsigned char lds_raw[];
    LAS unsigned char* lds = (LAS unsigned char*)lds_raw;
    const int tid = threadIdx.x, lane = tid & 63, wave = __builtin_amdgcn_readfirstlane(tid >> 6), G = gridDim.x, bx = blockIdx.x;
    if (tid < 64) ((LAS unsigned*)(lds + LDSCTL_OFF))[tid] = 0u;
    __syncthreads();
    unsigned* ctl = (unsigned*)(a.ws + WS_CTL);
    XcdBarrier bar; bar.bar = ctl + CW_BAR; bar.x = 0; bar.st = nullptr;
    const bool use_bar = (a.ph_hi - a.ph_lo) > 1;
    if (use_bar) bar = xcd_barrier_post(ctl + CW_BAR, (volatile LAS unsigned*)(lds + LDSCTL_OFF));
    const int lo = a.ph_lo, hi = a.ph_hi;
#ifndef PH_MASK
#define PH_MASK 0x1ff
#endif
#define IN(k) (lo <= (k) && (k) < hi)
#define EN(b) ((PH_MASK >> (b)) & 1)
#ifndef REP_MASK
#define REP_MASK 0
#endif
#ifndef REP_EXTRA
#define REP_EXTRA 2
#endif
#define REPS(b) (1 + ((REP_MASK >> (b)) & 1) * REP_EXTRA)
#define REP_BEGIN(b) for (int rep_ = 0; rep_ < REPS(b); ++rep_) {
#define REP_END(b) if (rep_ + 1 < REPS(b)) xcd_barrier(bar); }
#define SEAM(k) do { if (IN((k) + 1)) xcd_barrier(bar); } while (0)
#define PHASE_IDS() int tidp = tid; asm volatile("" : "+v"(tidp)); const int lanep = tidp & 63, wavep = __builtin_amdgcn_readfirstlane(tidp >> 6); (void)lanep; (void)wavep
    if (EN(0) && IN(0)) { REP_BEGIN(0) PHASE_IDS(); ph_prologue_a(a, lds, tidp, lanep, wavep, bx, G); REP_END(0) SEAM(0); }
    if (EN(1) && IN(1)) { REP_BEGIN(1) PHASE_IDS(); ph_prologue_b(a, lds, tidp, lanep, wavep, bx, G); REP_END(1) SEAM(1); }
    for (int l = 0; l < NL; ++l) {
        const int pb = 2 + 7 * l;
        const float* mod = (const float*)(a.ws + WS_MOD);
        if (EN(2) && IN(pb + 0)) {
            REP_BEGIN(2) PHASE_IDS();
            pg8::Gemm g{(const pg8::bf16_t*)(a.ws + WS_H), (const pg8::bf16_t*)(a.ws + WS_WIN) + (size_t)l * INW * D, T, NP, D}; pg8::StaticOrder S; S.init(T, NP, G, bx);
            pg8::EpiBf16P E{(pg8::bf16_t*)(a.ws + WS_PROJ), NP};
            pg8::gemm_phase<pg8::EpiBf16P, pg8::StaticOrder, true, true>(lds + RING_OFF, g, S, E, tidp);
            for (int ch = bx; ch < NCHUNK; ch += G) gate_prep(a, l, lds, tidp, lanep, wavep, ch);
            REP_END(2) SEAM(pb + 0);
        }
        if (EN(3) && IN(pb + 1)) { REP_BEGIN(3) PHASE_IDS(); for (int un = bx; un < 256; un += G) gla_unit(a, lds, tidp, lanep, wavep, un); REP_END(3) SEAM(pb + 1); }
        if (EN(4) && IN(pb + 2)) { REP_BEGIN(4) PHASE_IDS(); for (int ch = bx; ch < NCHUNK; ch += G) mixpost_chunk(a, l, lanep, wavep, ch); REP_END(4) SEAM(pb + 2); }
        if (EN(5) && IN(pb + 3)) {
            REP_BEGIN(5) PHASE_IDS();
            pg8::Gemm g{(const pg8::bf16_t*)(a.ws + WS_Y), (const pg8::bf16_t*)(a.ws + WS_WOUT) + (size_t)l * D * D, T, D, D}; pg8::StaticOrder S; S.init(T, D, G, bx);
            pg8::EpiResid E{(float*)(a.ws + WS_Z), l == 0 ? a.in[0] : (const float*)(a.ws + WS_X), mod + (size_t)l * NB * 6 * D + 2 * D, ALPHA};
            pg8::gemm_phase<pg8::EpiResid, pg8::StaticOrder, true, true>(lds + RING_OFF, g, S, E, tidp);
            REP_END(5) SEAM(pb + 3);
        }
        if (EN(6) && IN(pb + 4)) { REP_BEGIN(6) PHASE_IDS(); for (int ch = bx; ch < NCHUNK; ch += G) ln1_chunk(a, l, lanep, wavep, ch); REP_END(6) SEAM(pb + 4); }
        if (EN(7) && IN(pb + 5)) {
            REP_BEGIN(7) PHASE_IDS();
            pg8::Gemm g{(const pg8::bf16_t*)(a.ws + WS_H2), (const pg8::bf16_t*)(a.ws + WS_WQ) + (size_t)l * D * D, T, D, D}; pg8::StaticOrder S; S.init(T, D, G, bx);
            pg8::EpiBf16P E{(pg8::bf16_t*)(a.ws + WS_Q), D};
            pg8::gemm_phase<pg8::EpiBf16P, pg8::StaticOrder, true, true>(lds + RING_OFF, g, S, E, tidp);
            REP_END(7) SEAM(pb + 5);
        }
#ifndef PEER_DBG
#define PEER_DBG 0
#endif
#ifndef L2PROBE
#define L2PROBE 0
#endif
        if (EN(8) && IN(pb + 6)) {
            REP_BEGIN(8)
            for (int ch = bx; ch < NCHUNK; ch += G) { { PHASE_IDS(); peer_retrieve(a, l, lds, lanep, wavep, ch); } __syncthreads(); { PHASE_IDS(); peer_experts(a, l, lds, lanep, wavep, ch); } __syncthreads(); }
            REP_END(8) SEAM(pb + 6);
        }
    }
#undef IN
#undef SEAM
}

extern "C" void kernel_launch(void* const* d_in, const int* in_sizes, int n_in, void* d_out, int out_size, void* d_ws, size_t ws_size, hipStream_t stream) {
    static int grid = 0;
    if (grid == 0) {
        if (n_in != 19 || in_sizes[0] != T * D || out_size != T * D || ws_size < WS_END) { fprintf(stderr, "kernel_launch: unexpected shapes / workspace (%d inputs, ws %zu); nothing launched\n", n_in, ws_size); grid = -1; return; }
        int dev = 0, cus = 0, per_cu = 0;
        if (hipGetDevice(&dev) != hipSuccess || hipDeviceGetAttribute(&cus, hipDeviceAttributeMultiprocessorCount, dev) != hipSuccess) { grid = -1; return; }
        if (hipFuncSetAttribute((const void*)mk_fwd, hipFuncAttributeMaxDynamicSharedMemorySize, LDS_BYTES) != hipSuccess) { fprintf(stderr, "kernel_launch: hipFuncSetAttribute failed\n"); grid = -1; return; }
        if (hipOccupancyMaxActiveBlocksPerMultiprocessor(&per_cu, (const void*)mk_fwd, NTHREADS, LDS_BYTES) != hipSuccess || per_cu < 1) fprintf(stderr, "kernel_launch: occupancy query reports %d\n", per_cu);
        (void)hipGetLastError();
        grid = cus;
    }
    if (grid < 0) return;
    if (hipMemsetAsync((char*)d_ws + WS_CTL, 0, CTL_ZERO_BYTES, stream) != hipSuccess) return;
    Args a{};
    for (int i = 0; i < 19; ++i) a.in[i] = (const float*)d_in[i];
    a.out = (float*)d_out; a.ws = (unsigned char*)d_ws;
#if MK_PER_PHASE
    for (int p = 0; p < NPHASES; ++p) { a.ph_lo = p; a.ph_hi = p + 1; hipLaunchKernelGGL(mk_fwd, dim3(grid), dim3(NTHREADS), LDS_BYTES, stream, a); }
#else
    a.ph_lo = 0; a.ph_hi = NPHASES;
    hipLaunchKernelGGL(mk_fwd, dim3(grid), dim3(NTHREADS), LDS_BYTES, stream, a);
#endif
}
```

Before: 7.418 ms.

## Store GLA output and PEER expert output in bf16, add optional int4 tables

The GLA output buffer and the PEER expert accumulation buffer now hold bf16 instead of fp32, and their consumers unpack bf16. The goal is to halve the memory traffic of these intermediates. The weight-transpose loop now loads into registers before writing to LDS, to overlap global loads. A TAB4 path (off by default) adds int4 expert tables plus a PE_REP_R repetition probe knob; both add complexity and extra bf16 rounding error.

```diff
diff --git a/kernel.hip b/kernel.hip
--- a/kernel.hip
+++ b/kernel.hip
@@ -263,6 +263,9 @@
 constexpr float ALPHA = 1.6817928305074290f, EPS = 1e-5f;
 constexpr int PQ = 0, PK = 512, PV = 1024, PR = 2048, PCB = 3072, PCC = 4096, PCH = 5120;
 constexpr int NWAVES = 8, NTHREADS = 512;
+#ifndef TAB4
+#define TAB4 0
+#endif
 constexpr int NPHASES = 2 + 7 * NL;
 
 constexpr size_t MiB = 1u << 20;
@@ -303,8 +306,11 @@
 
 __device__ __forceinline__ void transpose_item(const float* W, int ldw, int col0, bf16* WTrows, int k0, int nvalid, LAS float* scr, int lane) {
     const int n = lane & 31;
-#pragma unroll 8
-    for (int i = 0; i < 32; ++i) { const int kk = 2 * i + (lane >> 5); scr[kk * 33 + n] = (n < nvalid) ? W[(size_t)(k0 + kk) * ldw + col0 + n] : 0.f; }
+    float tv[32];
+#pragma unroll
+    for (int i = 0; i < 32; ++i) { const int kk = 2 * i + (lane >> 5); tv[i] = (n < nvalid) ? W[(size_t)(k0 + kk) * ldw + col0 + n] : 0.f; }
+#pragma unroll
+    for (int i = 0; i < 32; ++i) { const int kk = 2 * i + (lane >> 5); scr[kk * 33 + n] = tv[i]; }
     LDS_WAIT(); asm volatile("" ::: "memory");
     const int c = lane & 7;
 #pragma unroll
@@ -355,6 +361,28 @@
     }
     const size_t i0 = (size_t)bx * NTHREADS + tid, stride = (size_t)G * NTHREADS;
     cvt_stream(a.in[14], (bf16*)(a.ws + WS_KEYS), (size_t)NL * 8 * 2 * 128 * 128 / 4, i0, stride);
+#if TAB4
+    for (int row = gw; row < 2 * NL * NE; row += NGW) {
+        const int tbl = row / (NL * NE), r = row % (NL * NE);
+        const float* src = (tbl ? a.in[16] : a.in[15]) + (size_t)r * D;
+        f32x4 v[8]; float mx = 0.f;
+#pragma unroll
+        for (int c8 = 0; c8 < 8; ++c8) { v[c8] = *(const f32x4*)(src + (c8 * 64 + lane) * 4); mx = fmaxf(mx, fmaxf(fmaxf(fabsf(v[c8].x), fabsf(v[c8].y)), fmaxf(fabsf(v[c8].z), fabsf(v[c8].w)))); }
+        const unsigned sb = pk2(mx * (1.0f / 7.0f), 0.f) & 0xffffu; const float sc = bflo(sb);
+        const float inv = sc > 0.f ? 1.0f / sc : 0.f;
+        unsigned dw[4];
+#pragma unroll
+        for (int q = 0; q < 4; ++q) { unsigned w = 0;
+            const float lo[4] = {v[2 * q].x, v[2 * q].y, v[2 * q].z, v[2 * q].w}, hi[4] = {v[2 * q + 1].x, v[2 * q + 1].y, v[2 * q + 1].z, v[2 * q + 1].w};
+#pragma unroll
+            for (int j = 0; j < 4; ++j) { int a0 = (int)__builtin_rintf(lo[j] * inv), a1 = (int)__builtin_rintf(hi[j] * inv); a0 = a0 < -7 ? -7 : (a0 > 7 ? 7 : a0); a1 = a1 < -7 ? -7 : (a1 > 7 ? 7 : a1);
+                w |= ((unsigned)(a0 + 8) | ((unsigned)(a1 + 8) << 4)) << (8 * j); }
+            dw[q] = w; }
+        unsigned char* tb = a.ws + (tbl ? WS_VT : WS_UT);
+        *(v4u*)(tb + (size_t)r * 1024 + lane * 16) = (v4u){dw[0], dw[1], dw[2], dw[3]};
+        ((bf16*)(tb + 128 * MiB))[(size_t)r * 64 + lane] = (bf16)sb;
+    }
+#else
     for (int row = gw; row < 2 * NL * NE; row += NGW) {
         const int tbl = row / (NL * NE), r = row % (NL * NE);
         const float* src = (tbl ? a.in[16] : a.in[15]) + (size_t)r * D;
@@ -372,6 +400,7 @@
         *(v4u*)(dst + lane * 16) = (v4u){dw[0], dw[1], dw[2], dw[3]}; *(v4u*)(dst + (64 + lane) * 16) = (v4u){dw[4], dw[5], dw[6], dw[7]};
         if (lane == 0) ((float*)(a.ws + (tbl ? WS_SV : WS_SU)))[r] = mx * (1.0f / 127.0f);
     }
+#endif
 }
 
 __device__ __forceinline__ void ln_tail(const float (&z)[32], int t, int lane, const float* g, const float* bta, float* xout, const float* sh, const float* sc, bf16* hout, unsigned char* q8, float* q8s) {
@@ -407,7 +436,11 @@
         for (int c = 0; c < 8; ++c) { const int q0 = (int)__builtin_rintf(hv[c * 4] * inv), q1 = (int)__builtin_rintf(hv[c * 4 + 1] * inv), q2 = (int)__builtin_rintf(hv[c * 4 + 2] * inv), q3 = (int)__builtin_rintf(hv[c * 4 + 3] * inv);
             dw[c] = (unsigned)(q0 & 255) | ((unsigned)(q1 & 255) << 8) | ((unsigned)(q2 & 255) << 16) | ((unsigned)(q3 & 255) << 24); }
         unsigned char* dst = q8 + (size_t)t * D;
+#if TAB4
+        *(v4u*)(dst + lane * 32) = (v4u){dw[0], dw[1], dw[2], dw[3]}; *(v4u*)(dst + lane * 32 + 16) = (v4u){dw[4], dw[5], dw[6], dw[7]};
+#else
         *(v4u*)(dst + lane * 16) = (v4u){dw[0], dw[1], dw[2], dw[3]}; *(v4u*)(dst + (64 + lane) * 16) = (v4u){dw[4], dw[5], dw[6], dw[7]};
+#endif
         if (lane == 0) q8s[t] = mx * (1.0f / 127.0f);
     }
 }
@@ -479,7 +512,7 @@
 }
 
 __device__ __forceinline__ void gla_unit(const Args& a, LAS unsigned char* lds, int tid, int lane, int wave, int un) {
-    const bf16* proj = (const bf16*)(a.ws + WS_PROJ); const float* Ebuf = (const float*)(a.ws + WS_E); const float* dtot = (const float*)(a.ws + WS_DTOT); float* ogla = (float*)(a.ws + WS_OGLA);
+    const bf16* proj = (const bf16*)(a.ws + WS_PROJ); const float* Ebuf = (const float*)(a.ws + WS_E); const float* dtot = (const float*)(a.ws + WS_DTOT); bf16* ogla = (bf16*)(a.ws + WS_OGLA);
     const int dvs = un & 7, hh = (un >> 3) & 3, b = un >> 5;
     LAS bf16* kdT = (LAS bf16*)lds;
     LAS bf16* vT = (LAS bf16*)(lds + 18432);
@@ -510,7 +543,8 @@
         __syncthreads(); \
         f32x4 O_ = (f32x4){0.f, 0.f, 0.f, 0.f}; \
         _Pragma("unroll") for (int ks = 0; ks < 4; ++ks) { const bf16x8 A_ = *(const LAS bf16x8*)(ST + (dvt + l15) * 136 + 32 * ks + 8 * lq); O_ = __builtin_amdgcn_mfma_f32_16x16x32_bf16(A_, qc[ks], O_, 0, 0, 0); } \
-        *(f32x4*)(ogla + (size_t)(b * SEQ + (c) * 64 + jt + l15) * 1024 + hh * 256 + dvs * 32 + dvt + 4 * lq) = O_ * 0.08838834764831845f; } while (0)
+        { const f32x4 Os_ = O_ * 0.08838834764831845f; v2u ob_; ob_.x = pk2(Os_.x, Os_.y); ob_.y = pk2(Os_.z, Os_.w); \
+          *(v2u*)(ogla + (size_t)(b * SEQ + (c) * 64 + jt + l15) * 1024 + hh * 256 + dvs * 32 + dvt + 4 * lq) = ob_; } } while (0)
     GLA_LOAD(0, kn0, en0, vn0, qn0, dn0); GLA_LOAD(1, kn1, en1, vn1, qn1, dn1);
     GLA_PREP(kn0, en0, vn0, qn0, dn0);
     __syncthreads();
@@ -534,7 +568,7 @@
     for (int j = 0; j < 4; ++j) { o[2 * j] = bflo(p0[j]); o[2 * j + 1] = bfhi(p0[j]); o[8 + 2 * j] = bflo(p1[j]); o[8 + 2 * j + 1] = bfhi(p1[j]); }
 }
 __device__ __forceinline__ void mixpost_chunk(const Args& a, int l, int lane, int wave, int ch) {
-    const bf16* proj = (const bf16*)(a.ws + WS_PROJ); const float* ogla = (const float*)(a.ws + WS_OGLA); bf16* ybuf = (bf16*)(a.ws + WS_Y);
+    const bf16* proj = (const bf16*)(a.ws + WS_PROJ); const bf16* ogla = (const bf16*)(a.ws + WS_OGLA); bf16* ybuf = (bf16*)(a.ws + WS_Y);
     const int c0 = 16 * lane, tfirst = ch * 64 + wave * 8, sfirst = tfirst % SEQ;
     float gn[16], cw0[16], cw1[16], cw2[16], cn[16], u1[16], u2[16];
 #pragma unroll
@@ -552,8 +586,7 @@
 #pragma unroll 2
     for (int it = 0; it < 8; ++it) { const int t = tfirst + it; const bf16* pr = proj + (size_t)t * NP;
         float o[16], r[16], cb[16], cc[16], chh[16];
-#pragma unroll
-        for (int j = 0; j < 4; ++j) { const f32x4 v = *(const f32x4*)(ogla + (size_t)t * 1024 + c0 + 4 * j); o[4 * j] = v.x; o[4 * j + 1] = v.y; o[4 * j + 2] = v.z; o[4 * j + 3] = v.w; }
+        unpack16(*(const v4u*)(ogla + (size_t)t * 1024 + c0), *(const v4u*)(ogla + (size_t)t * 1024 + c0 + 8), o);
         unpack16(*(const v4u*)(pr + PR + c0), *(const v4u*)(pr + PR + c0 + 8), r);
         unpack16(*(const v4u*)(pr + PCB + c0), *(const v4u*)(pr + PCB + c0 + 8), cb);
         unpack16(*(const v4u*)(pr + PCC + c0), *(const v4u*)(pr + PCC + c0 + 8), cc);
@@ -698,14 +731,114 @@
 constexpr int NSLICE = 16, SLICE_SHIFT = 10;
 __device__ __forceinline__ int sdot4i(unsigned w, unsigned x, int acc) { return __builtin_amdgcn_sdot4((int)w, (int)x, acc, false); }
 __device__ __forceinline__ void fma_ub4(unsigned w, float s, float& y0, float& y1, float& y2, float& y3) { const uc4 b = __builtin_bit_cast(uc4, w); y0 += s * (float)b.x; y1 += s * (float)b.y; y2 += s * (float)b.z; y3 += s * (float)b.w; }
+#if TAB4
 __device__ __forceinline__ void peer_tail(const Args& a, int l, int t, int lane, const float* Yrow, const float* mb, const float* mbn, bool last) {
     const float* x1buf = (const float*)(a.ws + WS_X1);
     float z[32];
 #pragma unroll
+    for (int c8 = 0; c8 < 8; ++c8) { const int col = (c8 * 64 + lane) * 4;
+        const f32x4 yv = *(const f32x4*)(Yrow + lane * 32 + 4 * c8), x0 = *(const f32x4*)(x1buf + (size_t)t * D + col), g0 = *(const f32x4*)(mb + 5 * D + col);
+        z[c8 * 4] = ALPHA * x0.x + (1.f + g0.x) * yv.x; z[c8 * 4 + 1] = ALPHA * x0.y + (1.f + g0.y) * yv.y; z[c8 * 4 + 2] = ALPHA * x0.z + (1.f + g0.z) * yv.z; z[c8 * 4 + 3] = ALPHA * x0.w + (1.f + g0.w) * yv.w; }
+    ln_tail(z, t, lane, a.in[17] + (size_t)l * D, a.in[18] + (size_t)l * D, last ? a.out : (float*)(a.ws + WS_X), mbn, mbn + D, last ? (bf16*)nullptr : (bf16*)(a.ws + WS_H), nullptr, nullptr);
+}
+template <class TT, int N, int M> __device__ __forceinline__ void treduce(TT (&v)[N], int lane) {
+    const bool c0 = (lane & M) != 0, c1 = (lane & (2 * M)) != 0, c2 = (lane & (4 * M)) != 0;
+#pragma unroll
+    for (int m = 0; m < N / 2; ++m) { const TT keep = c0 ? v[2 * m + 1] : v[2 * m], send = c0 ? v[2 * m] : v[2 * m + 1]; v[m] = keep + __shfl_xor(send, M); }
+#pragma unroll
+    for (int m = 0; m < N / 4; ++m) { const TT keep = c1 ? v[2 * m + 1] : v[2 * m], send = c1 ? v[2 * m] : v[2 * m + 1]; v[m] = keep + __shfl_xor(send, 2 * M); }
+#pragma unroll
+    for (int m = 0; m < N / 8; ++m) { const TT keep = c2 ? v[2 * m + 1] : v[2 * m], send = c2 ? v[2 * m] : v[2 * m + 1]; v[m] = keep + __shfl_xor(send, 4 * M); }
+}
+__device__ __forceinline__ void peer_experts(const Args& a, int l, LAS unsigned char* lds, int lane0, int wave, int ch) {
+    const float* mod = (const float*)(a.ws + WS_MOD);
+    const unsigned char* ut = a.ws + WS_UT + (size_t)l * NE * 1024; const unsigned char* vt = a.ws + WS_VT + (size_t)l * NE * 1024; const unsigned char* hq8 = a.ws + WS_HQ8;
+    const bf16* us = (const bf16*)(a.ws + WS_UT + 128 * MiB) + (size_t)l * NE * 64; const bf16* vs = (const bf16*)(a.ws + WS_VT + 128 * MiB) + (size_t)l * NE * 64; const float* hsc = (const float*)(a.ws + WS_HSC);
+    float* Ybuf = (float*)(a.ws + WS_Z);
+    const LAS int* eg_e = (const LAS int*)lds; LAS float* sw = (LAS float*)(lds + 32768);
+    LAS float* apart = (LAS float*)(lds + 65536);
+    const int b = ch / NCH; const bool last = (l == NL - 1);
+    const float* mb = mod + ((size_t)l * NB + b) * 6 * D; const float* mbn = mod + ((size_t)(last ? l : l + 1) * NB + b) * 6 * D;
+    const int tlw = wave * 8;
+    { const int lane = lane0;
+#pragma unroll
+      for (int i = 0; i < 16; ++i) apart[tlw * 128 + i * 64 + lane] = 0.f; }
+    LDS_WAIT(); asm volatile("" ::: "memory");
+    {
+        int laneL = lane0; asm volatile("" : "+v"(laneL)); const int lane = laneL;
+        const int g = lane >> 3, l7 = lane & 7;
+        v4u bufA[8], bufB[8]; unsigned short scA[8], scB[8]; v4u hA0, hA1, hN0, hN1; float accv[16];
+#define CU_LOAD(buf, sc_, hidx_) do { const int cs_ = (hidx_) >> 4, tl_ = tlw + (((hidx_) >> 1) & 7), hf_ = (hidx_) & 1; const unsigned seg_ = (unsigned)(cs_ * 8 + l7); \
+            _Pragma("unroll") for (int i_ = 0; i_ < 8; ++i_) { const unsigned e_ = (unsigned)eg_e[tl_ * 128 + 8 * (8 * hf_ + i_) + g]; buf[i_] = *(const v4u*)(ut + (size_t)(e_ * 1024u + seg_ * 16u)); sc_[i_] = us[(size_t)(e_ * 64u + seg_)]; } } while (0)
+#define CU_HLOAD(hidx_) do { const int cs_ = (hidx_) >> 4, tl_ = tlw + (((hidx_) >> 1) & 7); const unsigned char* hp_ = hq8 + (size_t)(ch * 64 + tl_) * D + (cs_ * 8 + l7) * 32; hN0 = *(const v4u*)hp_; hN1 = *(const v4u*)(hp_ + 16); } while (0)
+#define CU_COMP(buf, sc_, hf_) do { int hs_ = 0; \
+            _Pragma("unroll") for (int q_ = 0; q_ < 4; ++q_) { hs_ = sdot4i(hA0[q_], 0x01010101u, hs_); hs_ = sdot4i(hA1[q_], 0x01010101u, hs_); } \
+            _Pragma("unroll") for (int i_ = 0; i_ < 8; ++i_) { int s_ = 0; \
+                _Pragma("unroll") for (int q_ = 0; q_ < 4; ++q_) { const unsigned w_ = buf[i_][q_]; const unsigned he_ = q_ < 2 ? hA0[2 * q_] : hA1[2 * q_ - 4], ho_ = q_ < 2 ? hA0[2 * q_ + 1] : hA1[2 * q_ - 3]; \
+                    s_ = sdot4i(w_ & 0x0f0f0f0fu, he_, s_); s_ = sdot4i((w_ >> 4) & 0x0f0f0f0fu, ho_, s_); } \
+                accv[8 * (hf_) + i_] = bflo((unsigned)sc_[i_]) * (float)(s_ - 8 * hs_); } } while (0)
+        CU_LOAD(bufA, scA, 0); CU_HLOAD(0);
+        for (int hidx = 0; hidx < 128; hidx += 2) {
+            CU_LOAD(bufB, scB, hidx + 1);
+            hA0 = hN0; hA1 = hN1; if (hidx + 2 < 128) CU_HLOAD(hidx + 2);
+            CU_COMP(bufA, scA, 0);
+            if (hidx + 2 < 128) CU_LOAD(bufA, scA, hidx + 2);
+            CU_COMP(bufB, scB, 1);
+            treduce<float, 16, 1>(accv, lane);
+            { const int tl_ = tlw + ((hidx >> 1) & 7); apart[tl_ * 128 + 8 * l7 + g] += accv[0]; apart[tl_ * 128 + 8 * (8 + l7) + g] += accv[1]; }
+        }
+#undef CU_LOAD
+#undef CU_HLOAD
+#undef CU_COMP
+        LDS_WAIT(); asm volatile("" ::: "memory");
+        for (int it = 0; it < 8; ++it) { const int tl = tlw + it; const float shs = hsc[ch * 64 + tl];
+            const float w0 = sw[tl * 128 + lane] * gelu_tanh_f(apart[tl * 128 + lane] * shs), w1 = sw[tl * 128 + 64 + lane] * gelu_tanh_f(apart[tl * 128 + 64 + lane] * shs);
+            sw[tl * 128 + lane] = w0; sw[tl * 128 + 64 + lane] = w1; }
+        LDS_WAIT(); asm volatile("" ::: "memory");
+    }
+    {
+        int laneL = lane0; asm volatile("" : "+v"(laneL)); const int lane = laneL;
+        const int g = lane >> 3, l7 = lane & 7;
+        v4u bufA[8], bufB[8]; unsigned short scA[8], scB[8]; float y[32]; float offs;
+#define CV_LOAD(buf, sc_, hidx_) do { const int cs_ = (hidx_) >> 4, tl_ = tlw + (((hidx_) >> 1) & 7), hf_ = (hidx_) & 1; const unsigned seg_ = (unsigned)(cs_ * 8 + l7); \
+            _Pragma("unroll") for (int i_ = 0; i_ < 8; ++i_) { const unsigned e_ = (unsigned)eg_e[tl_ * 128 + 8 * (8 * hf_ + i_) + g]; buf[i_] = *(const v4u*)(vt + (size_t)(e_ * 1024u + seg_ * 16u)); sc_[i_] = vs[(size_t)(e_ * 64u + seg_)]; } } while (0)
+#define CV_COMP(buf, sc_, hidx_) do { const int tl_ = tlw + (((hidx_) >> 1) & 7), hf_ = (hidx_) & 1; \
+            _Pragma("unroll") for (int i_ = 0; i_ < 8; ++i_) { const float ws_ = sw[tl_ * 128 + 8 * (8 * hf_ + i_) + g] * bflo((unsigned)sc_[i_]); offs += ws_; \
+                _Pragma("unroll") for (int q_ = 0; q_ < 4; ++q_) { const unsigned w_ = buf[i_][q_]; \
+                    fma_ub4(w_ & 0x0f0f0f0fu, ws_, y[8 * q_], y[8 * q_ + 1], y[8 * q_ + 2], y[8 * q_ + 3]); fma_ub4((w_ >> 4) & 0x0f0f0f0fu, ws_, y[8 * q_ + 4], y[8 * q_ + 5], y[8 * q_ + 6], y[8 * q_ + 7]); } } } while (0)
+        CV_LOAD(bufA, scA, 0);
+        for (int hidx = 0; hidx < 128; hidx += 2) {
+            CV_LOAD(bufB, scB, hidx + 1);
+#pragma unroll
+            for (int q = 0; q < 32; ++q) y[q] = 0.f;
+            offs = 0.f;
+            CV_COMP(bufA, scA, hidx);
+            if (hidx + 2 < 128) CV_LOAD(bufA, scA, hidx + 2);
+            CV_COMP(bufB, scB, hidx + 1);
+            treduce<float, 32, 8>(y, lane);
+            offs += __shfl_xor(offs, 8); offs += __shfl_xor(offs, 16); offs += __shfl_xor(offs, 32);
+            { const int cs_ = hidx >> 4, tl_ = tlw + ((hidx >> 1) & 7); float* yr_ = Ybuf + (size_t)(ch * 64 + tl_) * D + (cs_ * 8 + l7) * 32 + g; const float o8_ = 8.0f * offs;
+              yr_[0] = y[0] - o8_; yr_[8] = y[1] - o8_; yr_[16] = y[2] - o8_; yr_[24] = y[3] - o8_; }
+        }
+#undef CV_LOAD
+#undef CV_COMP
+    }
+    asm volatile("s_waitcnt vmcnt(0)" ::: "memory");
+    __builtin_amdgcn_fence(__ATOMIC_ACQUIRE, "agent");
+    asm volatile("s_waitcnt vmcnt(0)" ::: "memory");
+    for (int it = 0; it < 8; ++it) { int laneT = lane0; asm volatile("" : "+v"(laneT)); const int t = ch * 64 + tlw + it;
+        peer_tail(a, l, t, laneT, Ybuf + (size_t)t * D, mb, mbn, last); }
+}
+#else
+__device__ __forceinline__ void peer_tail(const Args& a, int l, int t, int lane, const float* Yrow, const float* mb, const float* mbn, bool last) {
+    const float* x1buf = (const float*)(a.ws + WS_X1);
+    float z[32];
+#pragma unroll
     for (int c = 0; c < 2; ++c)
 #pragma unroll
         for (int k = 0; k < 4; ++k) { const int c8 = 4 * c + k, col = (c8 * 64 + lane) * 4;
-            const f32x4 yv = *(const f32x4*)(Yrow + (c * 64 + lane) * 16 + 4 * k), x0 = *(const f32x4*)(x1buf + (size_t)t * D + col), g0 = *(const f32x4*)(mb + 5 * D + col);
+            const v2u yb = *(const v2u*)((const bf16*)Yrow + (c * 64 + lane) * 16 + 4 * k); const f32x4 yv = (f32x4){bflo(yb.x), bfhi(yb.x), bflo(yb.y), bfhi(yb.y)};
+            const f32x4 x0 = *(const f32x4*)(x1buf + (size_t)t * D + col), g0 = *(const f32x4*)(mb + 5 * D + col);
             z[c8 * 4] = ALPHA * x0.x + (1.f + g0.x) * yv.x; z[c8 * 4 + 1] = ALPHA * x0.y + (1.f + g0.y) * yv.y; z[c8 * 4 + 2] = ALPHA * x0.z + (1.f + g0.z) * yv.z; z[c8 * 4 + 3] = ALPHA * x0.w + (1.f + g0.w) * yv.w; }
     ln_tail(z, t, lane, a.in[17] + (size_t)l * D, a.in[18] + (size_t)l * D, last ? a.out : (float*)(a.ws + WS_X), mbn, mbn + D, last ? (bf16*)nullptr : (bf16*)(a.ws + WS_H), nullptr, nullptr);
 }
@@ -773,8 +906,8 @@
             _Pragma("unroll") for (int i_ = 0; i_ < 16; ++i_) { const float wr_ = sw[tl_ * 128 + 8 * i_ + g]; \
                 _Pragma("unroll") for (int q_ = 0; q_ < 4; ++q_) fma_ub4(buf[i_][q_], wr_, y_[4 * q_], y_[4 * q_ + 1], y_[4 * q_ + 2], y_[4 * q_ + 3]); } \
             treduce16<float, 8>(y_, lane); \
-            const float woff_ = 128.0f * wtotl[tl_]; float* yr_ = Ybuf + (size_t)(ch * 64 + tl_) * D + cs_ * 128 + l7 * 16 + g; \
-            yr_[0] = y_[0] - woff_; yr_[8] = y_[1] - woff_; } while (0)
+            const float woff_ = 128.0f * wtotl[tl_]; bf16* yr_ = (bf16*)Ybuf + (size_t)(ch * 64 + tl_) * D + cs_ * 128 + l7 * 16 + g; \
+            yr_[0] = (bf16)(pk2(y_[0] - woff_, 0.f) & 0xffffu); yr_[8] = (bf16)(pk2(y_[1] - woff_, 0.f) & 0xffffu); } while (0)
         CV_LOAD(bufA, 0);
         for (int idx = 0; idx < 128; idx += 2) {
             CV_LOAD(bufB, idx + 1);
@@ -789,8 +922,10 @@
     __builtin_amdgcn_fence(__ATOMIC_ACQUIRE, "agent");
     asm volatile("s_waitcnt vmcnt(0)" ::: "memory");
     for (int it = 0; it < 8; ++it) { int laneT = lane0; asm volatile("" : "+v"(laneT)); const int t = ch * 64 + tlw + it;
-        peer_tail(a, l, t, laneT, Ybuf + (size_t)t * D, mb, mbn, last); }
-}
+        peer_tail(a, l, t, laneT, (const float*)((const bf16*)Ybuf + (size_t)t * D), mb, mbn, last); }
+}
+
+#endif
 
 #ifndef MK_PER_PHASE
 #define MK_PER_PHASE 0
@@ -855,12 +990,15 @@
 #ifndef PEER_DBG
 #define PEER_DBG 0
 #endif
+#ifndef PE_REP_R
+#define PE_REP_R 1
+#endif
 #ifndef L2PROBE
 #define L2PROBE 0
 #endif
         if (EN(8) && IN(pb + 6)) {
             REP_BEGIN(8)
-            for (int ch = bx; ch < NCHUNK; ch += G) { { PHASE_IDS(); peer_retrieve(a, l, lds, lanep, wavep, ch); } __syncthreads(); { PHASE_IDS(); peer_experts(a, l, lds, lanep, wavep, ch); } __syncthreads(); }
+            for (int ch = bx; ch < NCHUNK; ch += G) { for (int repr_ = 0; repr_ < PE_REP_R; ++repr_) { PHASE_IDS(); peer_retrieve(a, l, lds, lanep, wavep, ch); __syncthreads(); } __syncthreads(); { PHASE_IDS(); peer_experts(a, l, lds, lanep, wavep, ch); } __syncthreads(); }
             REP_END(8) SEAM(pb + 6);
         }
     }
```

Result: no change. 7.320 ms (-1.3%).
